# Performance work log

Measured on AMD Instinct MI355X. Metric: run time of the kernel, lower is better.

Reference implementation:

```python
"""One inference step (DEPTH layers) of a Hymba-style hybrid decoder whose mixing width is split into two parallel head groups:
  group A: sliding-window (left window 128) grouped-query attention with learned per-head sinks, ALiBi and QK-norm
  group B: S5-style complex-diagonal state-space layer (64 groups of 16 channels, 64-dim complex state each) + half-GLU
followed by a dense squared-ReLU MLP. The same weights serve a prompt group and a sample group.

Inputs:
  x_prompt      (BATCH, SEQ, D_MODEL)          positions 0..SEQ-1
  x_sample      (DEC_BATCH, DEC_SEQ, D_MODEL)  positions PAST_LEN..PAST_LEN+DEC_SEQ-1
  cache_k       (DEPTH, DEC_BATCH, WINDOW, N_KV_HEADS, HEAD_DIM)  keys of positions PAST_LEN-WINDOW..PAST_LEN-1
  cache_v       (DEPTH, DEC_BATCH, WINDOW, N_KV_HEADS, HEAD_DIM)
  state_ssm_re  (DEPTH, DEC_BATCH, N_SSM_GROUPS, STATE_DIM)  real part of the SSM state after PAST_LEN tokens
  state_ssm_im  (DEPTH, DEC_BATCH, N_SSM_GROUPS, STATE_DIM)  imaginary part
  weights (each with a leading DEPTH axis)
Output tuple:
  y_prompt (BATCH, SEQ, D_MODEL), y_sample (DEC_BATCH, DEC_SEQ, D_MODEL),
  new_cache_k_prompt, new_cache_v_prompt (DEPTH, BATCH, WINDOW, N_KV_HEADS, HEAD_DIM)  last WINDOW rows of the prompt
  new_state_ssm_re_prompt, new_state_ssm_im_prompt (DEPTH, BATCH, N_SSM_GROUPS, STATE_DIM)
  new_cache_k_sample, new_cache_v_sample (DEPTH, DEC_BATCH, WINDOW, N_KV_HEADS, HEAD_DIM)  updated window buffers
  new_state_ssm_re_sample, new_state_ssm_im_sample (DEPTH, DEC_BATCH, N_SSM_GROUPS, STATE_DIM)
"""
import math
import jax, jax.numpy as jnp
from jax import lax

D_MODEL = 2048
BATCH = 8
SEQ = 2048
DEPTH = 1
DEC_BATCH = 128
DEC_SEQ = 4

ATTN_WIDTH = D_MODEL // 2
SSM_WIDTH = D_MODEL - ATTN_WIDTH
HEAD_DIM = 64
N_HEADS = ATTN_WIDTH // HEAD_DIM
N_KV_HEADS = 4
Q_PER_KV = N_HEADS // N_KV_HEADS
KV_WIDTH = N_KV_HEADS * HEAD_DIM
WINDOW = 128
BLOCK = 128
SSM_GROUP = 16
N_SSM_GROUPS = SSM_WIDTH // SSM_GROUP
STATE_DIM = 64
D_FF = 4 * D_MODEL
PROJ_WIDTH = ATTN_WIDTH + 2 * KV_WIDTH + SSM_WIDTH
EPS = 1e-6
NEG_INF = -1e30
DT_MIN = 1e-3
DT_MAX = 1e-1


def rmsnorm(x, g):
    xf = x.astype(jnp.float32)
    r = lax.rsqrt(jnp.mean(xf * xf, axis=-1, keepdims=True) + EPS)
    return (xf * r * g.astype(jnp.float32)).astype(x.dtype)


def alibi_slopes():
    h = jnp.arange(1, N_HEADS + 1, dtype=jnp.float32)
    return jnp.exp2(-8.0 * h / N_HEADS).reshape(N_KV_HEADS, Q_PER_KV)


def split_projection(z):
    n, t = z.shape[:2]
    o1 = ATTN_WIDTH
    o2 = o1 + KV_WIDTH
    o3 = o2 + KV_WIDTH
    q = z[..., :o1].reshape(n, t, N_KV_HEADS, Q_PER_KV, HEAD_DIM)
    k = z[..., o1:o2].reshape(n, t, N_KV_HEADS, HEAD_DIM)
    v = z[..., o2:o3].reshape(n, t, N_KV_HEADS, HEAD_DIM)
    u = z[..., o3:]
    return q, k, v, u


def band_probs(scores, delta, valid, slopes, sinks):
    s = scores - slopes[:, :, None, None] * delta.astype(jnp.float32)
    s = jnp.where(valid, s, NEG_INF)
    sink = sinks[:, :, None]
    m = jnp.maximum(jnp.max(s, axis=-1), sink)
    p = jnp.exp(s - m[..., None])
    denom = jnp.sum(p, axis=-1) + jnp.exp(sink - m)
    return p / denom[..., None]


def prompt_window_attention(q, k, v, slopes, sinks):
    b, s = q.shape[:2]
    nb = s // BLOCK
    qb = q.reshape(b, nb, BLOCK, N_KV_HEADS, Q_PER_KV, HEAD_DIM)
    pad = jnp.zeros((b, BLOCK, N_KV_HEADS, HEAD_DIM), k.dtype)
    kp = jnp.concatenate([pad, k], axis=1).reshape(b, nb + 1, BLOCK, N_KV_HEADS, HEAD_DIM)
    vp = jnp.concatenate([pad, v], axis=1).reshape(b, nb + 1, BLOCK, N_KV_HEADS, HEAD_DIM)
    kb = jnp.concatenate([kp[:, :-1], kp[:, 1:]], axis=2)
    vb = jnp.concatenate([vp[:, :-1], vp[:, 1:]], axis=2)
    scores = jnp.einsum('bnqkrd,bnskd->bnkrqs', qb, kb,
                        preferred_element_type=jnp.float32) * (HEAD_DIM ** -0.5)
    i = jnp.arange(BLOCK)[:, None]
    j = jnp.arange(2 * BLOCK)[None, :]
    delta = i + BLOCK - j
    key_pos = jnp.arange(nb)[:, None, None] * BLOCK - BLOCK + j[None]
    valid = (delta >= 0) & (delta <= WINDOW) & (key_pos >= 0)
    p = band_probs(scores, delta, valid[:, None, None], slopes, sinks)
    out = jnp.einsum('bnkrqs,bnskd->bnqkrd', p.astype(v.dtype), vb)
    return out.reshape(b, s, ATTN_WIDTH)


def sample_window_attention(q, k_new, v_new, cache_k, cache_v, slopes, sinks):
    n, t = q.shape[:2]
    k_all = jnp.concatenate([cache_k.astype(k_new.dtype), k_new], axis=1)
    v_all = jnp.concatenate([cache_v.astype(v_new.dtype), v_new], axis=1)
    scores = jnp.einsum('nqkrd,nskd->nkrqs', q, k_all,
                        preferred_element_type=jnp.float32) * (HEAD_DIM ** -0.5)
    i = jnp.arange(t)[:, None]
    j = jnp.arange(WINDOW + t)[None, :]
    delta = i + WINDOW - j
    valid = (delta >= 0) & (delta <= WINDOW)
    p = band_probs(scores, delta, valid, slopes, sinks)
    out = jnp.einsum('nkrqs,nskd->nqkrd', p.astype(v_all.dtype), v_all)
    return out.reshape(n, t, ATTN_WIDTH), k_all[:, -WINDOW:], v_all[:, -WINDOW:]


def ssm_discretize(A_re, A_im, log_dt, B_re, B_im):
    A = lax.complex(A_re.astype(jnp.float32), A_im.astype(jnp.float32))
    dt = jnp.exp(log_dt.astype(jnp.float32))[:, None]
    A_bar = jnp.exp(A * dt)
    B = lax.complex(B_re.astype(jnp.float32), B_im.astype(jnp.float32))
    B_bar = ((A_bar - 1.0) / A)[..., None] * B
    return A_bar, B_bar


def ssm_combine(e1, e2):
    a1, b1 = e1
    a2, b2 = e2
    return a1 * a2, a2 * b1 + b2


def ssm_mixer(u, h0_re, h0_im, A_bar, B_bar, C_re, C_im, D_skip):
    n, t = u.shape[:2]
    uf = u.astype(jnp.float32).reshape(n, t, N_SSM_GROUPS, SSM_GROUP)
    bu = jnp.einsum('ntgh,gph->ntgp', uf.astype(jnp.complex64), B_bar)
    h0 = lax.complex(h0_re.astype(jnp.float32), h0_im.astype(jnp.float32))
    bu = bu.at[:, 0].add(A_bar * h0)
    a = jnp.broadcast_to(A_bar, bu.shape)
    _, h = lax.associative_scan(ssm_combine, (a, bu), axis=1)
    C = lax.complex(C_re.astype(jnp.float32), C_im.astype(jnp.float32))
    y = jnp.real(jnp.einsum('ntgp,ghp->ntgh', h, C)) \
        + D_skip.astype(jnp.float32).reshape(N_SSM_GROUPS, SSM_GROUP) * uf
    h_last = h[:, -1]
    return y.reshape(n, t, SSM_WIDTH), jnp.real(h_last), jnp.imag(h_last)


def hybrid_layer(x, cache_k, cache_v, h0_re, h0_im, p):
    t = x.shape[1]
    z = rmsnorm(x, p['attn_norm_g']) @ p['w_in']
    q, k, v, u = split_projection(z)
    q = rmsnorm(q, p['q_norm_g'])
    k = rmsnorm(k, p['k_norm_g'])
    slopes = alibi_slopes()
    sinks = p['attn_sinks'].astype(jnp.float32).reshape(N_KV_HEADS, Q_PER_KV)
    if cache_k is None:
        attn = prompt_window_attention(q, k, v, slopes, sinks)
        new_k = k[:, t - WINDOW:]
        new_v = v[:, t - WINDOW:]
    else:
        attn, new_k, new_v = sample_window_attention(q, k, v, cache_k, cache_v, slopes, sinks)
    A_bar, B_bar = ssm_discretize(p['ssm_A_re'], p['ssm_A_im'], p['ssm_log_dt'],
                                  p['ssm_B_re'], p['ssm_B_im'])
    y_ssm, h_re, h_im = ssm_mixer(u, h0_re, h0_im, A_bar, B_bar,
                                  p['ssm_C_re'], p['ssm_C_im'], p['ssm_D'])
    g = jax.nn.gelu(y_ssm)
    ssm_out = (g * jax.nn.sigmoid(g @ p['w_glu'].astype(jnp.float32)
                                  + p['b_glu'].astype(jnp.float32))).astype(x.dtype)
    mix = jnp.concatenate([rmsnorm(attn, p['attn_out_g']),
                           rmsnorm(ssm_out, p['ssm_out_g'])], axis=-1)
    h = x + mix @ p['w_out']
    y = h + jnp.square(jax.nn.relu(rmsnorm(h, p['mlp_norm_g']) @ p['w_mlp_up'])) @ p['w_mlp_down']
    return y, new_k, new_v, h_re.astype(h0_re.dtype), h_im.astype(h0_im.dtype)


def setup_inputs(seed: int = 0) -> dict:
    key = jax.random.key(seed)
    ks = jax.random.split(key, 32)
    f32 = jnp.float32
    nrm = lambda k, shape, s: jax.random.normal(k, shape, f32) * s
    gain = lambda k, shape: 1.0 + 0.05 * jax.random.normal(k, shape, f32)
    L = DEPTH
    G, P, H = N_SSM_GROUPS, STATE_DIM, SSM_GROUP
    a_im_base = math.pi * jnp.arange(P, dtype=f32)
    return {
        'x_prompt': nrm(ks[0], (BATCH, SEQ, D_MODEL), 1.0),
        'x_sample': nrm(ks[1], (DEC_BATCH, DEC_SEQ, D_MODEL), 1.0),
        'cache_k': nrm(ks[2], (L, DEC_BATCH, WINDOW, N_KV_HEADS, HEAD_DIM), 1.0),
        'cache_v': nrm(ks[3], (L, DEC_BATCH, WINDOW, N_KV_HEADS, HEAD_DIM), 1.0),
        'state_ssm_re': nrm(ks[4], (L, DEC_BATCH, G, P), 0.3),
        'state_ssm_im': nrm(ks[5], (L, DEC_BATCH, G, P), 0.3),
        'attn_norm_g': gain(ks[6], (L, D_MODEL)),
        'w_in': nrm(ks[7], (L, D_MODEL, PROJ_WIDTH), D_MODEL ** -0.5),
        'q_norm_g': gain(ks[8], (L, HEAD_DIM)),
        'k_norm_g': gain(ks[9], (L, HEAD_DIM)),
        'attn_sinks': nrm(ks[10], (L, N_HEADS), 1.0),
        'ssm_A_re': -0.5 + 0.01 * jax.random.normal(ks[11], (L, G, P), f32),
        'ssm_A_im': a_im_base + 0.01 * jax.random.normal(ks[12], (L, G, P), f32),
        'ssm_log_dt': jax.random.uniform(ks[13], (L, G), f32, math.log(DT_MIN), math.log(DT_MAX)),
        'ssm_B_re': nrm(ks[14], (L, G, P, H), (2 * H) ** -0.5),
        'ssm_B_im': nrm(ks[15], (L, G, P, H), (2 * H) ** -0.5),
        'ssm_C_re': nrm(ks[16], (L, G, H, P), (2 * P) ** -0.5),
        'ssm_C_im': nrm(ks[17], (L, G, H, P), (2 * P) ** -0.5),
        'ssm_D': nrm(ks[18], (L, SSM_WIDTH), 1.0),
        'w_glu': nrm(ks[19], (L, SSM_WIDTH, SSM_WIDTH), SSM_WIDTH ** -0.5),
        'b_glu': nrm(ks[20], (L, SSM_WIDTH), 0.01),
        'attn_out_g': gain(ks[21], (L, ATTN_WIDTH)),
        'ssm_out_g': gain(ks[22], (L, SSM_WIDTH)),
        'w_out': nrm(ks[23], (L, D_MODEL, D_MODEL), D_MODEL ** -0.5),
        'mlp_norm_g': gain(ks[24], (L, D_MODEL)),
        'w_mlp_up': nrm(ks[25], (L, D_MODEL, D_FF), D_MODEL ** -0.5),
        'w_mlp_down': nrm(ks[26], (L, D_FF, D_MODEL), D_FF ** -0.5),
    }


def reference(x_prompt, x_sample, cache_k, cache_v, state_ssm_re, state_ssm_im,
              attn_norm_g, w_in, q_norm_g, k_norm_g, attn_sinks,
              ssm_A_re, ssm_A_im, ssm_log_dt, ssm_B_re, ssm_B_im, ssm_C_re, ssm_C_im, ssm_D,
              w_glu, b_glu, attn_out_g, ssm_out_g, w_out, mlp_norm_g, w_mlp_up, w_mlp_down):
    xp = x_prompt
    xs = x_sample
    zeros_state = jnp.zeros((x_prompt.shape[0], N_SSM_GROUPS, STATE_DIM), jnp.float32)
    nkp, nvp, nrp, nip = [], [], [], []
    nks, nvs, nrs, nis = [], [], [], []
    for l in range(DEPTH):
        p = dict(attn_norm_g=attn_norm_g[l], w_in=w_in[l], q_norm_g=q_norm_g[l],
                 k_norm_g=k_norm_g[l], attn_sinks=attn_sinks[l],
                 ssm_A_re=ssm_A_re[l], ssm_A_im=ssm_A_im[l], ssm_log_dt=ssm_log_dt[l],
                 ssm_B_re=ssm_B_re[l], ssm_B_im=ssm_B_im[l],
                 ssm_C_re=ssm_C_re[l], ssm_C_im=ssm_C_im[l], ssm_D=ssm_D[l],
                 w_glu=w_glu[l], b_glu=b_glu[l], attn_out_g=attn_out_g[l],
                 ssm_out_g=ssm_out_g[l], w_out=w_out[l], mlp_norm_g=mlp_norm_g[l],
                 w_mlp_up=w_mlp_up[l], w_mlp_down=w_mlp_down[l])
        xp, kp, vp, hrp, hip = hybrid_layer(xp, None, None, zeros_state, zeros_state, p)
        xs, ks_, vs_, hrs, his = hybrid_layer(xs, cache_k[l], cache_v[l],
                                              state_ssm_re[l], state_ssm_im[l], p)
        nkp.append(kp); nvp.append(vp); nrp.append(hrp); nip.append(hip)
        nks.append(ks_); nvs.append(vs_); nrs.append(hrs); nis.append(his)
    return (xp, xs,
            jnp.stack(nkp), jnp.stack(nvp), jnp.stack(nrp), jnp.stack(nip),
            jnp.stack(nks), jnp.stack(nvs), jnp.stack(nrs), jnp.stack(nis))
```

## Files before the change

kernel.hip:

```cpp
#ifndef MK_PER_PHASE
#define MK_PER_PHASE 0
#endif
#include <hip/hip_runtime.h>
#include <hip/hip_cooperative_groups.h>
#include <cstdio>
#include <cstdint>
namespace cg = cooperative_groups;
namespace pg8 {
#define PG8_LAS __attribute__((address_space(3)))
typedef unsigned short bf16_t;
typedef short bf16x8 __attribute__((ext_vector_type(8)));
typedef float f32x4 __attribute__((ext_vector_type(4)));
typedef unsigned u32x4 __attribute__((ext_vector_type(4)));
constexpr int BM = 256, BK = 64, HALF = 128, HTB = HALF * BK * 2  , STAGE_BYTES = 8 * HTB, NXCD = 8, WGM = 8;

__host__ __device__ __forceinline__ int lds_byte(int r, int c) { const int st = (r >> 4) * 2 + (c >> 5), rr = r & 15, cc = c & 31, ob = rr * 64 + cc * 2; return st * 1024 + (ob ^ (((ob >> 9) & 1) << 5)); }
__host__ __device__ __forceinline__ void stage_rc(int b, int& R, int& C) { const int st = b / 1024, sb = b % 1024, swz = sb ^ (((sb >> 9) & 1) << 5); R = (st >> 1) * 16 + swz / 64; C = (st & 1) * 32 + (swz % 64) / 2; }
__host__ __device__ __forceinline__ int perm32(int rho) { const int n = rho >> 4, i = rho & 15; return 8 * (i >> 2) + 4 * n + (i & 3); }

struct Unit { int pm, pn, k0, nt; };
struct Gemm { const bf16_t* A; const bf16_t* Bt; int M, N, K; };

struct StaticOrder {
    int nM, nN, nwg, G, c, ntk;
    __host__ __device__ void init(int M, int N, int G_, int c_, int K) { nM = M / BM; nN = N / BM; nwg = nM * nN; G = G_; c = c_; ntk = K / BK; }
    __host__ __device__ bool next(int i, Unit& u) const {
        const long L = (long)i * G + c; if (L >= nwg) return false;
        int wgid = (int)L; { const int q = nwg / NXCD, r = nwg % NXCD, xcd = wgid % NXCD, off = wgid / NXCD; wgid = (xcd < r ? xcd * (q + 1) : r * (q + 1) + (xcd - r) * q) + off; }
        const int nig = WGM * nN, gid = wgid / nig, fm = gid * WGM, gsz = (nM - fm) < WGM ? (nM - fm) : WGM;
        u.pm = fm + ((wgid % nig) % gsz); u.pn = (wgid % nig) / gsz; u.k0 = 0; u.nt = ntk; return true;
    }
    __device__ __forceinline__ void a_ready(const Unit&) const {}
    __device__ __forceinline__ void done(const Unit&) const {}
};

__device__ __forceinline__ unsigned cvt_pk_bf16(float lo, float hi) { unsigned r; asm volatile("v_cvt_pk_bf16_f32 %0, %1, %2" : "=v"(r) : "v"(lo), "v"(hi)); return r; }
typedef float f32x2 __attribute__((ext_vector_type(2)));
__device__ __forceinline__ float bf_lo(unsigned w) { return __uint_as_float(w << 16); }
__device__ __forceinline__ float bf_hi(unsigned w) { return __uint_as_float(w & 0xffff0000u); }
template <int ACT> struct EpiStoreBf16 {
    static constexpr bool PERM = true, AFTER_DRAIN = false;
    bf16_t* O; int ldc;
    __device__ __forceinline__ void operator()(const f32x4 (&acc)[2][2][4][2], const Unit& u, int wr, int wc, int fr, int fq) const {
        const int row0 = u.pm * BM + wr * 64 + fr; const int col0 = u.pn * BM + wc * 32 + 8 * fq;
#pragma unroll
        for (int ai = 0; ai < 2; ++ai)
#pragma unroll
            for (int m = 0; m < 4; ++m) { bf16_t* rowp = O + (size_t)(row0 + ai * HALF + m * 16) * ldc + col0;
#pragma unroll
                for (int bj = 0; bj < 2; ++bj) { f32x4 v0 = acc[ai][bj][m][0], v1 = acc[ai][bj][m][1];
                    if (ACT == 2) {
#pragma unroll
                        for (int i = 0; i < 4; ++i) { const float a = fmaxf(v0[i], 0.f), b = fmaxf(v1[i], 0.f); v0[i] = a * a; v1[i] = b * b; } }
                    u32x4 w; w.x = cvt_pk_bf16(v0[0], v0[1]); w.y = cvt_pk_bf16(v0[2], v0[3]); w.z = cvt_pk_bf16(v1[0], v1[1]); w.w = cvt_pk_bf16(v1[2], v1[3]);
                    *(u32x4*)(rowp + bj * HALF) = w; } }
    }
};
struct EpiGlu {
    static constexpr bool PERM = true, AFTER_DRAIN = false;
    const bf16_t* Gm; bf16_t* O; const float* bias;
    __device__ __forceinline__ void operator()(const f32x4 (&acc)[2][2][4][2], const Unit& u, int wr, int wc, int fr, int fq) const {
        const int row0 = u.pm * BM + wr * 64 + fr; const int col0 = u.pn * BM + wc * 32 + 8 * fq;
#pragma unroll
        for (int bj = 0; bj < 2; ++bj) { const f32x4 b0 = *(const f32x4*)(bias + col0 + bj * HALF), b1 = *(const f32x4*)(bias + col0 + bj * HALF + 4);
#pragma unroll
            for (int ai = 0; ai < 2; ++ai)
#pragma unroll
                for (int m = 0; m < 4; ++m) { const size_t off = (size_t)(row0 + ai * HALF + m * 16) * 1024 + col0 + bj * HALF;
                    const u32x4 gw = *(const u32x4*)(Gm + off);
                    const f32x4 a0 = acc[ai][bj][m][0] + b0, a1 = acc[ai][bj][m][1] + b1;
                    float g[8] = {bf_lo(gw.x), bf_hi(gw.x), bf_lo(gw.y), bf_hi(gw.y), bf_lo(gw.z), bf_hi(gw.z), bf_lo(gw.w), bf_hi(gw.w)};
                    float o[8];
#pragma unroll
                    for (int i = 0; i < 4; ++i) { o[i] = g[i] / (1.f + __expf(-a0[i])); o[4 + i] = g[4 + i] / (1.f + __expf(-a1[i])); }
                    u32x4 w; w.x = cvt_pk_bf16(o[0], o[1]); w.y = cvt_pk_bf16(o[2], o[3]); w.z = cvt_pk_bf16(o[4], o[5]); w.w = cvt_pk_bf16(o[6], o[7]);
                    *(u32x4*)(O + off) = w; } }
    }
};
struct EpiHres {
    static constexpr bool PERM = false, AFTER_DRAIN = false;
    const float* xp; const float* xs; float* Y; bf16_t* HG; const float* gm; float* rowss;
    __device__ __forceinline__ void operator()(const f32x4 (&acc)[2][2][4][2], const Unit& u, int wr, int wc, int fr, int fq) const {
        typedef unsigned u32x2v __attribute__((ext_vector_type(2)));
        const int colb = u.pn * BM + wc * 32 + 4 * fq;
#pragma unroll
        for (int ai = 0; ai < 2; ++ai)
#pragma unroll
            for (int m = 0; m < 4; ++m) { const int row = u.pm * BM + ai * HALF + wr * 64 + m * 16 + fr;
                const float* xrow = row < 16384 ? xp + (size_t)row * 2048 : xs + (size_t)(row - 16384) * 2048;
                float ss = 0.f;
#pragma unroll
                for (int bj = 0; bj < 2; ++bj)
#pragma unroll
                    for (int n = 0; n < 2; ++n) { const int col = colb + bj * HALF + n * 16;
                        const f32x4 xv = *(const f32x4*)(xrow + col); const f32x4 gv = *(const f32x4*)(gm + col);
                        const f32x4 h = xv + acc[ai][bj][m][n];
                        *(f32x4*)(Y + (size_t)row * 2048 + col) = h;
                        ss += (h[0] * h[0] + h[1] * h[1]) + (h[2] * h[2] + h[3] * h[3]);
                        u32x2v w; w.x = cvt_pk_bf16(h[0] * gv[0], h[1] * gv[1]); w.y = cvt_pk_bf16(h[2] * gv[2], h[3] * gv[3]);
                        *(u32x2v*)(HG + (size_t)row * 2048 + col) = w; }
                ss += __shfl_xor(ss, 16); ss += __shfl_xor(ss, 32);
                if (fq == 0) unsafeAtomicAdd(rowss + row, ss); }
    }
};
struct EpiDown {
    static constexpr bool PERM = false, AFTER_DRAIN = false;
    float* Y; const float* rowss;
    __device__ __forceinline__ void operator()(const f32x4 (&acc)[2][2][4][2], const Unit& u, int wr, int wc, int fr, int fq) const {
        const int colb = u.pn * BM + wc * 32 + 4 * fq;
#pragma unroll
        for (int ai = 0; ai < 2; ++ai)
#pragma unroll
            for (int m = 0; m < 4; ++m) { const int row = u.pm * BM + ai * HALF + wr * 64 + m * 16 + fr;
                const float ssr = __hip_atomic_load(rowss + row, __ATOMIC_RELAXED, __HIP_MEMORY_SCOPE_AGENT);
                const float r2 = 1.0f / (ssr * (1.0f / 2048.0f) + 1e-6f);
#pragma unroll
                for (int bj = 0; bj < 2; ++bj)
#pragma unroll
                    for (int n = 0; n < 2; ++n) { float* p = Y + (size_t)row * 2048 + colb + bj * HALF + n * 16; const f32x4 h = *(const f32x4*)p; *(f32x4*)p = h + acc[ai][bj][m][n] * r2; } }
    }
};
struct EpiPartial {
    static constexpr bool PERM = false, AFTER_DRAIN = false;
    float* P; int kper;
    __device__ __forceinline__ void operator()(const f32x4 (&acc)[2][2][4][2], const Unit& u, int wr, int wc, int fr, int fq) const {
        const int colb = u.pn * BM + wc * 32 + 4 * fq; float* base = P + (size_t)(u.k0 / kper) * (512 * 2048);
#pragma unroll
        for (int ai = 0; ai < 2; ++ai)
#pragma unroll
            for (int m = 0; m < 4; ++m) { const int row = (u.pm - 64) * BM + ai * HALF + wr * 64 + m * 16 + fr;
#pragma unroll
                for (int bj = 0; bj < 2; ++bj)
#pragma unroll
                    for (int n = 0; n < 2; ++n) *(f32x4*)(base + (size_t)row * 2048 + colb + bj * HALF + n * 16) = acc[ai][bj][m][n]; }
    }
};
template <int NN  , int NS  , int NTK  > struct SampleSplitOrder {
    int G, c;
    __device__ __forceinline__ void init(int G_, int c_) { G = G_; c = c_; }
    __device__ __forceinline__ bool next(int i, Unit& u) const {
        const int item = i * G + c; if (item >= 2 * NN * NS) return false;
        const int t = item / NS, s = item % NS; u.pm = 64 + t / NN; u.pn = t % NN; u.nt = NTK / NS; u.k0 = s * (NTK / NS) * BK; return true;
    }
    __device__ __forceinline__ void a_ready(const Unit&) const {}
    __device__ __forceinline__ void done(const Unit&) const {}
};

template <class Epi, class Sched, bool ALIGN_EPI = false, bool SP2 = false>
__device__ __forceinline__ void gemm_phase(PG8_LAS unsigned char* lds, const Gemm g, const Sched& S, const Epi& E) {
    int tid_ = threadIdx.x; asm volatile("" : "+v"(tid_));
    const int tid = tid_, wid = __builtin_amdgcn_readfirstlane(tid >> 6), lane = tid & 63, wr = wid >> 2, wc = wid & 3, fr = lane & 15, fq = lane >> 4;
    const int K = g.K; int nt;
    unsigned voffA[2], voffB[2];
#pragma unroll
    for (int i = 0; i < 2; ++i) { int R, C; stage_rc(tid * 16 + i * 8192, R, C); const int Rb = Epi::PERM ? ((R & ~31) + perm32(R & 31)) : R;
        voffA[i] = (unsigned)(R * K + C) * 2u; voffB[i] = (unsigned)(Rb * K + C) * 2u; }
    const size_t kstep = (size_t)(BK * 2);
    const size_t hstep = (size_t)HALF * K * 2;
    const size_t tstep = 2 * hstep;
    const unsigned ldsw = (unsigned)wid * 1024u;
    const int aoff = lds_byte(wr * 64 + fr, fq * 8), boff = lds_byte(wc * 32 + fr, fq * 8);
#define PG8_SA(b, h) (((b) * 2 + (h)) * HTB)
#define PG8_SB(b, h) ((4 + (b) * 2 + (h)) * HTB)
#define PG8_STAGE(bufoff, gbase, voff) do { _Pragma("unroll") for (int _i = 0; _i < 2; ++_i) \
        __builtin_amdgcn_global_load_lds((const unsigned*)((const char*)(gbase) + (voff)[_i]), (PG8_LAS unsigned*)(lds + (bufoff) + ldsw + _i * 8192), 16, 0, 0); } while (0)
#define PG8_LDA(dst, b, h) do { _Pragma("unroll") for (int m = 0; m < 4; ++m) _Pragma("unroll") for (int k = 0; k < 2; ++k) dst[m][k] = *(const PG8_LAS bf16x8*)(lds + PG8_SA(b, h) + aoff + m * 2048 + k * 1024); } while (0)
#define PG8_LDB(dst, b, h) do { _Pragma("unroll") for (int n = 0; n < 2; ++n) _Pragma("unroll") for (int k = 0; k < 2; ++k) dst[n][k] = *(const PG8_LAS bf16x8*)(lds + PG8_SB(b, h) + boff + n * 2048 + k * 1024); } while (0)
#define PG8_MMA(ai, bj, At, Bt) do { __builtin_amdgcn_s_setprio(1); _Pragma("unroll") for (int m = 0; m < 4; ++m) _Pragma("unroll") for (int n = 0; n < 2; ++n) _Pragma("unroll") for (int k = 0; k < 2; ++k) \
        acc[ai][bj][m][n] = __builtin_amdgcn_mfma_f32_16x16x32_bf16(Bt[n][k], At[m][k], acc[ai][bj][m][n], 0, 0, 0); __builtin_amdgcn_s_setprio(0); } while (0)
#define PG8_WAIT_V(n) asm volatile("s_waitcnt vmcnt(" #n ")" ::: "memory")
#define PG8_WAIT_L(n) asm volatile("s_waitcnt lgkmcnt(" #n ")" ::: "memory")
#define PG8_BAR __builtin_amdgcn_s_barrier()
#define PG8_SCHED __builtin_amdgcn_sched_barrier(0)
    Unit cur, nxt; int ui = 0;
    if (!S.next(0, cur)) return;
    nt = cur.nt;
    f32x4 acc[2][2][4][2];
#pragma unroll
    for (int a = 0; a < 2; ++a)
#pragma unroll
        for (int b = 0; b < 2; ++b)
#pragma unroll
            for (int m = 0; m < 4; ++m)
#pragma unroll
                for (int n = 0; n < 2; ++n) acc[a][b][m][n] = (f32x4){0.f, 0.f, 0.f, 0.f};
    bf16x8 At[4][2], B0[2][2], B1[2][2];
    const char* cA = (const char*)g.A + (size_t)cur.pm * tstep + (size_t)cur.k0 * 2; const char* cB = (const char*)g.Bt + (size_t)cur.pn * tstep + (size_t)cur.k0 * 2;
    S.a_ready(cur);
    if constexpr (SP2) {
        PG8_STAGE(PG8_SB(0, 0), cB, voffB); PG8_STAGE(PG8_SB(0, 1), cB + hstep, voffB); PG8_STAGE(PG8_SA(0, 0), cA, voffA); PG8_STAGE(PG8_SA(0, 1), cA + hstep, voffA);
        if (wr == 1) PG8_BAR;
        PG8_WAIT_V(2); PG8_BAR;
        PG8_STAGE(PG8_SB(1, 0), cB + kstep, voffB); PG8_STAGE(PG8_SA(1, 0), cA + kstep, voffA); PG8_STAGE(PG8_SB(1, 1), cB + hstep + kstep, voffB);
        PG8_WAIT_V(6); PG8_BAR;
    } else {
        PG8_STAGE(PG8_SB(0, 0), cB, voffB); PG8_STAGE(PG8_SA(0, 0), cA, voffA); PG8_STAGE(PG8_SB(0, 1), cB + hstep, voffB); PG8_STAGE(PG8_SA(0, 1), cA + hstep, voffA);
        if (wr == 1) PG8_BAR;
        PG8_WAIT_V(4); PG8_BAR;
        PG8_STAGE(PG8_SB(1, 0), cB + kstep, voffB); PG8_STAGE(PG8_SA(1, 0), cA + kstep, voffA); PG8_STAGE(PG8_SB(1, 1), cB + hstep + kstep, voffB);
        PG8_WAIT_V(6); PG8_BAR;
    }
    for (;;) {
        const bool has_next = S.next(ui + 1, nxt);
        const char* nA = has_next ? (const char*)g.A + (size_t)nxt.pm * tstep + (size_t)nxt.k0 * 2 : cA; const char* nB = has_next ? (const char*)g.Bt + (size_t)nxt.pn * tstep + (size_t)nxt.k0 * 2 : cB;
        for (int t = 0; t < nt; t += 2) {
            const bool last = (t == nt - 2);
            const char* a1 = cA + (size_t)(t + 1) * kstep;
            const char* a2 = last ? nA : cA + (size_t)(t + 2) * kstep; const char* b2 = last ? nB : cB + (size_t)(t + 2) * kstep;
            const char* a3 = a2 + kstep; const char* b3 = b2 + kstep;
            if (last && has_next) S.a_ready(nxt);
            if constexpr (SP2) {
            PG8_LDB(B0, 0, 0); PG8_LDB(B1, 0, 1); PG8_SCHED; PG8_LDA(At, 0, 0); PG8_STAGE(PG8_SA(1, 1), a1 + hstep, voffA);
            PG8_WAIT_V(8); PG8_WAIT_L(0); PG8_BAR; PG8_MMA(0, 0, At, B0); PG8_MMA(0, 1, At, B1); PG8_BAR; PG8_SCHED;
            PG8_LDA(At, 0, 1); PG8_STAGE(PG8_SB(0, 0), b2, voffB); PG8_STAGE(PG8_SB(0, 1), b2 + hstep, voffB); PG8_STAGE(PG8_SA(0, 0), a2, voffA);
            PG8_WAIT_V(8); PG8_WAIT_L(0); PG8_BAR; PG8_MMA(1, 0, At, B0); PG8_MMA(1, 1, At, B1); PG8_BAR; PG8_SCHED;
            PG8_LDB(B0, 1, 0); PG8_LDB(B1, 1, 1); PG8_SCHED; PG8_LDA(At, 1, 0); PG8_STAGE(PG8_SA(0, 1), a2 + hstep, voffA);
            PG8_WAIT_V(8); PG8_WAIT_L(0); PG8_BAR; PG8_MMA(0, 0, At, B0); PG8_MMA(0, 1, At, B1); PG8_BAR; PG8_SCHED;
            PG8_LDA(At, 1, 1); PG8_STAGE(PG8_SB(1, 0), b3, voffB); PG8_STAGE(PG8_SB(1, 1), b3 + hstep, voffB); PG8_STAGE(PG8_SA(1, 0), a3, voffA);
            PG8_WAIT_V(8); PG8_WAIT_L(0); PG8_BAR; PG8_MMA(1, 0, At, B0); PG8_MMA(1, 1, At, B1); PG8_BAR; PG8_SCHED;
            } else {
            PG8_LDB(B0, 0, 0); PG8_SCHED; PG8_LDA(At, 0, 0); PG8_STAGE(PG8_SA(1, 1), a1 + hstep, voffA);
            PG8_WAIT_L(8); PG8_BAR; PG8_WAIT_L(0); PG8_MMA(0, 0, At, B0); PG8_BAR; PG8_SCHED;
            PG8_LDB(B1, 0, 1); PG8_STAGE(PG8_SB(0, 0), b2, voffB);
            PG8_BAR; PG8_WAIT_L(0); PG8_MMA(0, 1, At, B1); PG8_BAR;
            PG8_LDA(At, 0, 1); PG8_STAGE(PG8_SA(0, 0), a2, voffA);
            PG8_BAR; PG8_WAIT_L(0); PG8_MMA(1, 0, At, B0); PG8_BAR; PG8_SCHED;
            PG8_STAGE(PG8_SB(0, 1), b2 + hstep, voffB);
            PG8_WAIT_V(6); PG8_BAR; PG8_MMA(1, 1, At, B1); PG8_BAR;
            PG8_LDB(B0, 1, 0); PG8_SCHED; PG8_LDA(At, 1, 0); PG8_STAGE(PG8_SA(0, 1), a2 + hstep, voffA);
            PG8_WAIT_L(8); PG8_BAR; PG8_WAIT_L(0); PG8_MMA(0, 0, At, B0); PG8_BAR; PG8_SCHED;
            PG8_LDB(B1, 1, 1); PG8_STAGE(PG8_SB(1, 0), b3, voffB);
            PG8_BAR; PG8_WAIT_L(0); PG8_MMA(0, 1, At, B1); PG8_BAR;
            PG8_LDA(At, 1, 1); PG8_STAGE(PG8_SA(1, 0), a3, voffA);
            PG8_BAR; PG8_WAIT_L(0); PG8_MMA(1, 0, At, B0); PG8_BAR; PG8_SCHED;
            PG8_STAGE(PG8_SB(1, 1), b3 + hstep, voffB);
            PG8_WAIT_V(6); PG8_BAR; PG8_MMA(1, 1, At, B1); PG8_BAR;
            }
        }
        if constexpr (ALIGN_EPI) { if (wr == 0) PG8_BAR; }
        if constexpr (!Epi::AFTER_DRAIN) { E(acc, cur, wr, wc, fr, fq); S.done(cur); }
        if (!has_next) break;
#pragma unroll
        for (int a = 0; a < 2; ++a)
#pragma unroll
            for (int b = 0; b < 2; ++b)
#pragma unroll
                for (int m = 0; m < 4; ++m)
#pragma unroll
                    for (int n = 0; n < 2; ++n) acc[a][b][m][n] = (f32x4){0.f, 0.f, 0.f, 0.f};
        cur = nxt; cA = nA; cB = nB; ++ui; nt = cur.nt;
        if constexpr (ALIGN_EPI) { if (wr == 1) PG8_BAR; }
    }
    PG8_WAIT_V(0);
    if constexpr (!ALIGN_EPI) { if (wr == 0) PG8_BAR; }
    PG8_BAR;
    if constexpr (Epi::AFTER_DRAIN) { E.fused(acc, cur, wr, wc, fr, fq, lds, wid, lane); S.done(cur); }
#undef PG8_SA
#undef PG8_SB
#undef PG8_STAGE
#undef PG8_LDA
#undef PG8_LDB
#undef PG8_MMA
#undef PG8_WAIT_V
#undef PG8_WAIT_L
#undef PG8_BAR
#undef PG8_SCHED
}
}

#define LAS __attribute__((address_space(3)))
typedef unsigned short bf16;
typedef unsigned v4u __attribute__((ext_vector_type(4)));
typedef unsigned v2u __attribute__((ext_vector_type(2)));
typedef float f32x4 __attribute__((ext_vector_type(4)));
typedef float f32x16 __attribute__((ext_vector_type(16)));
typedef float f32x2 __attribute__((ext_vector_type(2)));
typedef short bf16x8 __attribute__((ext_vector_type(8)));

#ifndef MK_PER_PHASE
#define MK_PER_PHASE 0
#endif
constexpr int NPHASE = 9;
constexpr int NWAVES = 8, NTHR = 512;
constexpr int MP = 16384, MS = 512, MT = MP + MS;
constexpr int DM = 2048, PW = 2560, AW = 1024, SWD = 1024, FF = 8192;
constexpr float EPSN = 1e-6f, LOG2E = 1.4426950408889634f;
constexpr int LDS_PHASE = 152576;
constexpr int LDS_BYTES = LDS_PHASE + 64;

constexpr size_t MiB = 1u << 20;
constexpr size_t WS_CTL = 0, CTL_ZERO_BYTES = 128 * 1024, WS_BAR = 96 * 1024;
constexpr size_t WS_WIN = 1 * MiB, WS_WGLU = 11 * MiB, WS_WOUT = 13 * MiB, WS_WUP = 21 * MiB, WS_WDN = 53 * MiB;
constexpr size_t WS_WSF = 85 * MiB, WS_WHF = 89 * MiB, WS_TF = 93 * MiB, WS_LAM = 94 * MiB + 512 * 1024, WS_LAM16 = WS_LAM + 32768, WS_BBAR = WS_LAM + 65536;
constexpr size_t WS_HG = 96 * MiB;
constexpr size_t WS_PART = WS_HG;
constexpr size_t WS_ACT = 162 * MiB;
constexpr size_t WS_XN = 162 * MiB, WS_Z = 228 * MiB, WS_ATT = 311 * MiB, WS_G = 344 * MiB, WS_SO = 377 * MiB, WS_MIX = 410 * MiB, WS_END = 476 * MiB;

constexpr size_t O_Y = 0, O_KP = (size_t)MT * DM, O_VP = O_KP + 262144, O_RP = O_VP + 262144, O_IP = O_RP + 32768, O_KS = O_IP + 32768,
                 O_VS = O_KS + 4194304, O_RS = O_VS + 4194304, O_IS = O_RS + 524288, O_END = O_IS + 524288;

struct Args { const float* in[27]; float* out; unsigned char* ws; int ph_lo, ph_hi; };
enum { I_XP = 0, I_XS, I_CK, I_CV, I_SR, I_SI, I_ANG, I_WIN, I_QG, I_KG, I_SINK, I_ARE, I_AIM, I_LDT, I_BRE, I_BIM, I_CRE, I_CIM, I_D, I_WGLU, I_BGLU,
       I_AOG, I_SOG, I_WOUT, I_MNG, I_WUP, I_WDN };

__device__ __forceinline__ unsigned pk2(float lo, float hi) { unsigned r; asm("v_cvt_pk_bf16_f32 %0, %1, %2" : "=v"(r) : "v"(lo), "v"(hi)); return r; }
__device__ __forceinline__ unsigned f2bf(float f) { return pk2(f, 0.f) & 0xffffu; }
__device__ __forceinline__ float bflo(unsigned w) { return __uint_as_float(w << 16); }
__device__ __forceinline__ float bfhi(unsigned w) { return __uint_as_float(w & 0xffff0000u); }
__device__ __forceinline__ float wave_sum(float v) {
#pragma unroll
    for (int o = 1; o < 64; o <<= 1) v += __shfl_xor(v, o);
    return v;
}
__device__ __forceinline__ int crow(int r, int hi) { return (r & 3) + 8 * (r >> 2) + 4 * hi; }
__device__ __forceinline__ float gelu_tanh(float y) { const float z = 1.5957691216057308f * (y + 0.044715f * y * y * y); return y / (1.f + __expf(-z)); }

__device__ __forceinline__ void p0_transpose_item(const float* W, int K, int N, bf16* WT, LAS float* scr, int item, int lane) {
    const int nblk = N / 32, kb = item / nblk, nb = item % nblk, k0 = 64 * kb, n0 = 32 * nb;
    f32x4 v[8];
#pragma unroll
    for (int i = 0; i < 8; ++i) v[i] = *(const f32x4*)(W + (size_t)(k0 + 8 * i + (lane >> 3)) * N + n0 + 4 * (lane & 7));
#pragma unroll
    for (int i = 0; i < 8; ++i) { LAS float* d = scr + (8 * i + (lane >> 3)) * 33 + 4 * (lane & 7); d[0] = v[i].x; d[1] = v[i].y; d[2] = v[i].z; d[3] = v[i].w; }
    asm volatile("s_waitcnt lgkmcnt(0)" ::: "memory");
    const int c = lane & 7;
#pragma unroll
    for (int j = 0; j < 4; ++j) { const int n = (lane >> 3) + 8 * j; const LAS float* s = scr + (8 * c) * 33 + n;
        v4u o; o.x = pk2(s[0 * 33], s[1 * 33]); o.y = pk2(s[2 * 33], s[3 * 33]); o.z = pk2(s[4 * 33], s[5 * 33]); o.w = pk2(s[6 * 33], s[7 * 33]);
        *(v4u*)(WT + (size_t)(n0 + n) * K + k0 + 8 * c) = o; }
    asm volatile("s_waitcnt lgkmcnt(0)" ::: "memory");
}
struct cpx { float re, im; };
__device__ __forceinline__ cpx cmul(cpx a, cpx b) { return {a.re * b.re - a.im * b.im, a.re * b.im + a.im * b.re}; }
__device__ __forceinline__ cpx lam_pow(float a, float th, int n) { const float e = expf((float)n * a), x = (float)n * th; return {e * cosf(x), e * sinf(x)}; }
__device__ __forceinline__ cpx zoh_coef(float are, float aim, float dt) {
    const float a = dt * are, th = dt * aim, em1 = expm1f(a), s = sinf(th), c = cosf(th), sh = sinf(0.5f * th);
    const float nr = em1 * c - 2.f * sh * sh, ni = (em1 + 1.f) * s, den = are * are + aim * aim;
    return {(nr * are + ni * aim) / den, (ni * are - nr * aim) / den};
}

__device__ __forceinline__ void p0_prologue(const Args& A, LAS unsigned char* lds, int vcu, int G, int tid, int wave, int lane) {
    unsigned char* ws = A.ws;
    LAS float* scr = (LAS float*)(lds + wave * 8448);
    const int gw = vcu * NWAVES + wave, NGW = G * NWAVES;
    constexpr int I_1 = (DM / 64) * (PW / 32);
    for (int it = gw; it < I_1; it += NGW) p0_transpose_item(A.in[I_WIN], DM, PW, (bf16*)(ws + WS_WIN), scr, it, lane);
    {
        f32x4 gv[8];
#pragma unroll
        for (int j = 0; j < 8; ++j) gv[j] = ((const f32x4*)A.in[I_ANG])[lane + 64 * j];
        bf16* XN = (bf16*)(ws + WS_XN);
        for (int m = gw; m < MT; m += NGW) {
            const float* xrow = m < MP ? A.in[I_XP] + (size_t)m * DM : A.in[I_XS] + (size_t)(m - MP) * DM;
            f32x4 v[8]; float s = 0.f;
#pragma unroll
            for (int j = 0; j < 8; ++j) { v[j] = ((const f32x4*)xrow)[lane + 64 * j]; s += (v[j].x * v[j].x + v[j].y * v[j].y) + (v[j].z * v[j].z + v[j].w * v[j].w); }
            const float r = rsqrtf(wave_sum(s) * (1.f / DM) + EPSN);
            v2u* o8 = (v2u*)(XN + (size_t)m * DM) + lane;
#pragma unroll
            for (int j = 0; j < 8; ++j) { v2u w; w.x = pk2(v[j].x * r * gv[j].x, v[j].y * r * gv[j].y); w.y = pk2(v[j].z * r * gv[j].z, v[j].w * r * gv[j].w); o8[64 * j] = w; }
        }
    }
    const float* Are = A.in[I_ARE]; const float* Aim = A.in[I_AIM]; const float* Ldt = A.in[I_LDT];
    const float* Bre = A.in[I_BRE]; const float* Bim = A.in[I_BIM]; const float* Cre = A.in[I_CRE]; const float* Cim = A.in[I_CIM];
    const int gt = vcu * NTHR + tid, NT = G * NTHR;
    for (int idx = gt; idx < 4096; idx += NT) {
        const int g = idx >> 6, p = idx & 63; const float dt = expf(Ldt[g]), are = Are[idx], aim = Aim[idx];
        const cpx l1 = lam_pow(dt * are, dt * aim, 1), l16 = lam_pow(dt * are, dt * aim, 16), cf = zoh_coef(are, aim, dt);
        ((float2*)(ws + WS_LAM))[idx] = make_float2(l1.re, l1.im); ((float2*)(ws + WS_LAM16))[idx] = make_float2(l16.re, l16.im);
#pragma unroll 4
        for (int ch = 0; ch < 16; ++ch) { const cpx b = cmul(cf, cpx{Bre[idx * 16 + ch], Bim[idx * 16 + ch]}); ((float2*)(ws + WS_BBAR))[(g * 16 + ch) * 64 + p] = make_float2(b.re, b.im); }
    }
    for (int idx = gt; idx < 64 * 4 * 16 * 64; idx += NT) {
        const int l = idx & 63, s = (idx >> 6) & 15, rt = (idx >> 10) & 3, g = idx >> 12, r32 = l & 31, hi = l >> 5;
        const int m = 32 * rt + r32, p = m & 63, part = m >> 6, gp = g * 64 + p; const float dt = expf(Ldt[g]), are = Are[gp], aim = Aim[gp];
        const cpx w = cmul(lam_pow(dt * are, dt * aim, 15 - s), zoh_coef(are, aim, dt));
        float v[8];
#pragma unroll
        for (int j = 0; j < 8; ++j) { const int ch = 8 * hi + j; const float br = Bre[gp * 16 + ch], bi = Bim[gp * 16 + ch]; v[j] = part ? (w.re * bi + w.im * br) : (w.re * br - w.im * bi); }
        v4u o; o.x = pk2(v[0], v[1]); o.y = pk2(v[2], v[3]); o.z = pk2(v[4], v[5]); o.w = pk2(v[6], v[7]);
        ((v4u*)(ws + WS_WSF))[idx] = o;
    }
    for (int idx = gt; idx < 64 * 8 * 8 * 64; idx += NT) {
        const int l = idx & 63, kb = (idx >> 6) & 7, tt = (idx >> 9) & 7, g = idx >> 12, r32 = l & 31, hi = l >> 5;
        const int ti = r32 >> 4, chp = r32 & 15, tl = 2 * tt + ti; const float dt = expf(Ldt[g]);
        float v[8];
#pragma unroll
        for (int jp = 0; jp < 4; ++jp) { const int p = 8 * kb + 4 * hi + jp, gp = g * 64 + p;
            const cpx w = cmul(cpx{Cre[(g * 16 + chp) * 64 + p], Cim[(g * 16 + chp) * 64 + p]}, lam_pow(dt * Are[gp], dt * Aim[gp], tl + 1));
            v[2 * jp] = w.re; v[2 * jp + 1] = -w.im; }
        v4u o; o.x = pk2(v[0], v[1]); o.y = pk2(v[2], v[3]); o.z = pk2(v[4], v[5]); o.w = pk2(v[6], v[7]);
        ((v4u*)(ws + WS_WHF))[idx] = o;
    }
    __syncthreads();
    for (int g2 = vcu; g2 < 32; g2 += G) {
        LAS f32x2* pw = (LAS f32x2*)lds;
        LAS f32x2* cf = (LAS f32x2*)(lds + 16384);
        if (tid < 128) { const int gs = tid >> 6, p = tid & 63, gp = (2 * g2 + gs) * 64 + p; const float dt = expf(Ldt[2 * g2 + gs]), are = Are[gp], aim = Aim[gp];
            const cpx c1 = zoh_coef(are, aim, dt); cf[gs * 64 + p] = f32x2{c1.re, c1.im};
#pragma unroll 1
            for (int lag = 0; lag < 16; ++lag) { const cpx w = lam_pow(dt * are, dt * aim, lag); pw[(gs * 16 + lag) * 64 + p] = f32x2{w.re, w.im}; } }
        __syncthreads();
        {
            const int gs = tid >> 8, chp = (tid >> 4) & 15, ch = tid & 15, g = 2 * g2 + gs;
            float acc[16];
#pragma unroll
            for (int l = 0; l < 16; ++l) acc[l] = 0.f;
            for (int p = 0; p < 64; ++p) { const f32x2 c2 = cf[gs * 64 + p];
                const cpx q = cmul(cmul(cpx{Cre[(g * 16 + chp) * 64 + p], Cim[(g * 16 + chp) * 64 + p]}, cpx{c2.x, c2.y}), cpx{Bre[(g * 64 + p) * 16 + ch], Bim[(g * 64 + p) * 16 + ch]});
#pragma unroll
                for (int l = 0; l < 16; ++l) { const f32x2 w = pw[(gs * 16 + l) * 64 + p]; acc[l] += q.re * w.x - q.im * w.y; } }
            bf16* TF = (bf16*)(ws + WS_TF) + (size_t)g * 17 * 512;
            const int hi2 = ch >> 3, j = ch & 7;
#pragma unroll
            for (int l = 0; l < 16; ++l) { const unsigned short v = (unsigned short)f2bf(acc[l]);
                TF[(l * 64 + 32 * hi2 + 16 + chp) * 8 + j] = v;
                if (l < 15) TF[((l + 1) * 64 + 32 * hi2 + chp) * 8 + j] = v; }
            TF[(0 * 64 + 32 * hi2 + chp) * 8 + j] = 0;
            TF[(16 * 64 + 32 * hi2 + chp) * 8 + j] = 0; TF[(16 * 64 + 32 * hi2 + 16 + chp) * 8 + j] = 0;
        }
        __syncthreads();
    }
}

constexpr int KLS = 72, VTS = 264;
constexpr int LDS_K = 0, LDS_VT = 256 * KLS * 2;

__device__ __forceinline__ void attn_qtile(const LAS bf16* Kl, const LAS bf16* Vt, int kt0, const bf16x8 (&qf)[4], int iq, float slope2, float sink2, int jmin,
                                           f32x16 (&o)[2], float& inv_denom, int r32, int hi) {
    f32x16 S[5];
#pragma unroll
    for (int t5 = 0; t5 < 5; ++t5) {
        S[t5] = f32x16{};
#pragma unroll
        for (int d0 = 0; d0 < 4; ++d0) { const bf16x8 kf = *(const LAS bf16x8*)(Kl + (32 * (kt0 + t5) + r32) * KLS + 16 * d0 + 8 * hi); S[t5] = __builtin_amdgcn_mfma_f32_32x32x16_bf16(kf, qf[d0], S[t5], 0, 0, 0); }
    }
    float mx = sink2;
#pragma unroll
    for (int t5 = 0; t5 < 5; ++t5)
#pragma unroll
        for (int r = 0; r < 16; ++r) { const int j = 32 * (kt0 + t5) + crow(r, hi), delta = iq + 128 - j; const bool valid = (delta >= 0) && (delta <= 128) && (j >= jmin);
            const float s = valid ? S[t5][r] - slope2 * (float)delta : -1e30f; S[t5][r] = s; mx = fmaxf(mx, s); }
    mx = fmaxf(mx, __shfl_xor(mx, 32));
    float sum = 0.f;
#pragma unroll
    for (int t5 = 0; t5 < 5; ++t5)
#pragma unroll
        for (int r = 0; r < 16; ++r) { const float p = __builtin_amdgcn_exp2f(S[t5][r] - mx); sum += p; S[t5][r] = p; }
    sum += __shfl_xor(sum, 32);
    inv_denom = 1.0f / (sum + __builtin_amdgcn_exp2f(sink2 - mx));
    o[0] = f32x16{}; o[1] = f32x16{};
#pragma unroll
    for (int t5 = 0; t5 < 5; ++t5)
#pragma unroll
        for (int s2 = 0; s2 < 2; ++s2) {
            v4u pw; pw.x = pk2(S[t5][8 * s2 + 0], S[t5][8 * s2 + 1]); pw.y = pk2(S[t5][8 * s2 + 2], S[t5][8 * s2 + 3]); pw.z = pk2(S[t5][8 * s2 + 4], S[t5][8 * s2 + 5]); pw.w = pk2(S[t5][8 * s2 + 6], S[t5][8 * s2 + 7]);
            const bf16x8 pf = __builtin_bit_cast(bf16x8, pw);
#pragma unroll
            for (int dt = 0; dt < 2; ++dt) { const LAS bf16* vr = Vt + (32 * dt + r32) * VTS + 32 * (kt0 + t5) + 16 * s2 + 4 * hi;
                const v2u lo = *(const LAS v2u*)vr, hh = *(const LAS v2u*)(vr + 8); v4u vw; vw.x = lo.x; vw.y = lo.y; vw.z = hh.x; vw.w = hh.y;
                o[dt] = __builtin_amdgcn_mfma_f32_32x32x16_bf16(__builtin_bit_cast(bf16x8, vw), pf, o[dt], 0, 0, 0); }
        }
}
__device__ __forceinline__ void attn_qtile_fast(const LAS bf16* Kl, const LAS bf16* Vt, int kt0, const bf16x8 (&qf)[4], int iq, float slope2, float sink2,
                                                f32x16 (&o)[2], float& inv_denom, int r32, int hi) {
    f32x16 S[5];
    const float sbase = slope2 * (float)(4 * hi);
#pragma unroll
    for (int t5 = 0; t5 < 5; ++t5) {
        S[t5] = f32x16{};
#pragma unroll
        for (int d0 = 0; d0 < 4; ++d0) { const bf16x8 kf = *(const LAS bf16x8*)(Kl + (32 * (kt0 + t5) + r32) * KLS + 16 * d0 + 8 * hi); S[t5] = __builtin_amdgcn_mfma_f32_32x32x16_bf16(kf, qf[d0], S[t5], 0, 0, 0); }
    }
    const int D0 = iq + 128 - 32 * kt0 - 4 * hi, lo = D0 - 128;
    const float sinkp = sink2 + slope2 * (float)(iq + 128 - 32 * kt0);
    float m0 = -1e30f;
#pragma unroll
    for (int t5 = 0; t5 < 5; ++t5)
#pragma unroll
        for (int r = 0; r < 16; ++r) { const int off = 32 * t5 + (r & 3) + 8 * (r >> 2);
            float s = fmaf(slope2, (float)off, S[t5][r]);
            if (t5 == 0) s = (off >= lo) ? s : -1e30f;
            if (t5 == 4) s = (off <= D0) ? s : -1e30f;
            S[t5][r] = s; m0 = fmaxf(m0, s); }
    const float mloc = m0 + sbase;
    const float mx = fmaxf(sinkp, fmaxf(mloc, __shfl_xor(mloc, 32))), mxl = mx - sbase;
    float sum = 0.f;
#pragma unroll
    for (int t5 = 0; t5 < 5; ++t5)
#pragma unroll
        for (int r = 0; r < 16; ++r) { const float p = __builtin_amdgcn_exp2f(S[t5][r] - mxl); sum += p; S[t5][r] = p; }
    sum += __shfl_xor(sum, 32);
    inv_denom = 1.0f / (sum + __builtin_amdgcn_exp2f(sinkp - mx));
    o[0] = f32x16{}; o[1] = f32x16{};
#pragma unroll
    for (int t5 = 0; t5 < 5; ++t5)
#pragma unroll
        for (int s2 = 0; s2 < 2; ++s2) {
            v4u pw; pw.x = pk2(S[t5][8 * s2 + 0], S[t5][8 * s2 + 1]); pw.y = pk2(S[t5][8 * s2 + 2], S[t5][8 * s2 + 3]); pw.z = pk2(S[t5][8 * s2 + 4], S[t5][8 * s2 + 5]); pw.w = pk2(S[t5][8 * s2 + 6], S[t5][8 * s2 + 7]);
            const bf16x8 pf = __builtin_bit_cast(bf16x8, pw);
#pragma unroll
            for (int dt = 0; dt < 2; ++dt) { const LAS bf16* vr = Vt + (32 * dt + r32) * VTS + 32 * (kt0 + t5) + 16 * s2 + 4 * hi;
                const v2u lo2 = *(const LAS v2u*)vr, hh = *(const LAS v2u*)(vr + 8); v4u vw; vw.x = lo2.x; vw.y = lo2.y; vw.z = hh.x; vw.w = hh.y;
                o[dt] = __builtin_amdgcn_mfma_f32_32x32x16_bf16(__builtin_bit_cast(bf16x8, vw), pf, o[dt], 0, 0, 0); }
        }
}
__device__ __forceinline__ void stage_kv_from_z(const bf16* zrow, int kvh, int half, bool valid, LAS bf16* Kl, LAS bf16* Vt, int row, const float* gk, float* outk, float* outv) {
    v4u kw[4], vw[4];
#pragma unroll
    for (int i = 0; i < 4; ++i) { kw[i] = v4u{0u, 0u, 0u, 0u}; vw[i] = v4u{0u, 0u, 0u, 0u}; }
    if (valid) {
#pragma unroll
        for (int i = 0; i < 4; ++i) { kw[i] = *(const v4u*)(zrow + 1024 + kvh * 64 + 32 * half + 8 * i); vw[i] = *(const v4u*)(zrow + 1280 + kvh * 64 + 32 * half + 8 * i); }
    }
    float kf[32]; float ss = 0.f;
#pragma unroll
    for (int i = 0; i < 4; ++i) { kf[8 * i + 0] = bflo(kw[i].x); kf[8 * i + 1] = bfhi(kw[i].x); kf[8 * i + 2] = bflo(kw[i].y); kf[8 * i + 3] = bfhi(kw[i].y);
        kf[8 * i + 4] = bflo(kw[i].z); kf[8 * i + 5] = bfhi(kw[i].z); kf[8 * i + 6] = bflo(kw[i].w); kf[8 * i + 7] = bfhi(kw[i].w); }
#pragma unroll
    for (int i = 0; i < 32; ++i) ss += kf[i] * kf[i];
    ss += __shfl_xor(ss, 1);
    const float rk = rsqrtf(ss * (1.f / 64.f) + EPSN);
#pragma unroll
    for (int i = 0; i < 32; ++i) kf[i] = kf[i] * rk * gk[32 * half + i];
#pragma unroll
    for (int i = 0; i < 4; ++i) { v4u w; w.x = pk2(kf[8 * i], kf[8 * i + 1]); w.y = pk2(kf[8 * i + 2], kf[8 * i + 3]); w.z = pk2(kf[8 * i + 4], kf[8 * i + 5]); w.w = pk2(kf[8 * i + 6], kf[8 * i + 7]);
        *(LAS v4u*)(Kl + row * KLS + 32 * half + 8 * i) = w; }
#pragma unroll
    for (int i = 0; i < 4; ++i) { const unsigned ww[4] = {vw[i].x, vw[i].y, vw[i].z, vw[i].w};
#pragma unroll
        for (int q = 0; q < 4; ++q) { Vt[(32 * half + 8 * i + 2 * q) * VTS + row] = (bf16)(ww[q] & 0xffffu); Vt[(32 * half + 8 * i + 2 * q + 1) * VTS + row] = (bf16)(ww[q] >> 16); } }
    if (outk) {
#pragma unroll
        for (int i = 0; i < 8; ++i) ((f32x4*)(outk + 32 * half))[i] = f32x4{kf[4 * i], kf[4 * i + 1], kf[4 * i + 2], kf[4 * i + 3]};
#pragma unroll
        for (int i = 0; i < 4; ++i) { ((f32x4*)(outv + 32 * half))[2 * i] = f32x4{bflo(vw[i].x), bfhi(vw[i].x), bflo(vw[i].y), bfhi(vw[i].y)};
            ((f32x4*)(outv + 32 * half))[2 * i + 1] = f32x4{bflo(vw[i].z), bfhi(vw[i].z), bflo(vw[i].w), bfhi(vw[i].w)}; }
    }
}
__device__ __forceinline__ void load_q_raw(const bf16* zrow, int h, int hi, v4u (&qw)[4]) {
#pragma unroll
    for (int d0 = 0; d0 < 4; ++d0) qw[d0] = *(const v4u*)(zrow + h * 64 + 16 * d0 + 8 * hi);
}
__device__ __forceinline__ void finish_qfrags(const v4u (&qw)[4], const float* gq, bf16x8 (&qf)[4], int hi) {
    float ss = 0.f;
#pragma unroll
    for (int d0 = 0; d0 < 4; ++d0) {
        const float a0 = bflo(qw[d0].x), a1 = bfhi(qw[d0].x), a2 = bflo(qw[d0].y), a3 = bfhi(qw[d0].y), a4 = bflo(qw[d0].z), a5 = bfhi(qw[d0].z), a6 = bflo(qw[d0].w), a7 = bfhi(qw[d0].w);
        ss += (a0 * a0 + a1 * a1) + (a2 * a2 + a3 * a3) + (a4 * a4 + a5 * a5) + (a6 * a6 + a7 * a7); }
    ss += __shfl_xor(ss, 32);
    const float rq = rsqrtf(ss * (1.f / 64.f) + EPSN) * (0.125f * LOG2E);
#pragma unroll
    for (int d0 = 0; d0 < 4; ++d0) { const float* g = gq + 16 * d0 + 8 * hi; v4u w;
        w.x = pk2(bflo(qw[d0].x) * rq * g[0], bfhi(qw[d0].x) * rq * g[1]); w.y = pk2(bflo(qw[d0].y) * rq * g[2], bfhi(qw[d0].y) * rq * g[3]);
        w.z = pk2(bflo(qw[d0].z) * rq * g[4], bfhi(qw[d0].z) * rq * g[5]); w.w = pk2(bflo(qw[d0].w) * rq * g[6], bfhi(qw[d0].w) * rq * g[7]);
        qf[d0] = __builtin_bit_cast(bf16x8, w); }
}
__device__ __forceinline__ void load_qfrags(const bf16* zrow, int h, const float* gq, bf16x8 (&qf)[4], int hi) { v4u qw[4]; load_q_raw(zrow, h, hi, qw); finish_qfrags(qw, gq, qf, hi); }
__device__ __forceinline__ void store_attn_out(bf16* orow  , const f32x16 (&o)[2], float inv, int hi) {
#pragma unroll
    for (int dt = 0; dt < 2; ++dt)
#pragma unroll
        for (int r4 = 0; r4 < 4; ++r4) { v2u w; w.x = pk2(o[dt][4 * r4] * inv, o[dt][4 * r4 + 1] * inv); w.y = pk2(o[dt][4 * r4 + 2] * inv, o[dt][4 * r4 + 3] * inv);
            *(v2u*)(orow + 32 * dt + 8 * r4 + 4 * hi) = w; }
}

__device__ __forceinline__ void attn_prompt_unit(const Args& A, LAS unsigned char* lds, int b, int kvh, int qb, int tid, int wave, int lane) {
    LAS bf16* Kl = (LAS bf16*)(lds + LDS_K); LAS bf16* Vt = (LAS bf16*)(lds + LDS_VT);
    const bf16* Z = (const bf16*)(A.ws + WS_Z); bf16* ATT = (bf16*)(A.ws + WS_ATT);
    const int r32 = lane & 31, hi = lane >> 5;
    const int h = kvh * 4 + (wave >> 1);
    const int tok0 = b * 2048 + qb * 128 + 64 * (wave & 1) + r32;
    v4u qw0[4], qw1[4];
    load_q_raw(Z + (size_t)tok0 * PW, h, hi, qw0); load_q_raw(Z + (size_t)(tok0 + 32) * PW, h, hi, qw1);
    {
        const int row = tid >> 1, half = tid & 1, tok = (qb - 1) * 128 + row; const bool valid = tok >= 0;
        const bf16* zrow = Z + (size_t)(b * 2048 + (valid ? tok : 0)) * PW;
        float* outk = nullptr; float* outv = nullptr;
        if (qb == 15 && row >= 128) { const size_t o = ((size_t)(b * 128 + row - 128) * 4 + kvh) * 64; outk = A.out + O_KP + o; outv = A.out + O_VP + o; }
        stage_kv_from_z(zrow, kvh, half, valid, Kl, Vt, row, A.in[I_KG], outk, outv);
    }
    __syncthreads();
    const float slope2 = exp2f(-0.5f * (float)(h + 1)) * LOG2E, sink2 = A.in[I_SINK][h] * LOG2E;
#pragma unroll 1
    for (int jj = 0; jj < 2; ++jj) {
        const int jq = 2 * (wave & 1) + jj, tok = tok0 + 32 * jj;
        v4u qs[4];
#pragma unroll
        for (int d0 = 0; d0 < 4; ++d0) qs[d0] = jj ? qw1[d0] : qw0[d0];
        bf16x8 qf[4]; finish_qfrags(qs, A.in[I_QG], qf, hi);
        f32x16 o[2]; float inv;
        if (qb == 0) attn_qtile(Kl, Vt, jq, qf, 32 * jq + r32, slope2, sink2, 128, o, inv, r32, hi);
        else attn_qtile_fast(Kl, Vt, jq, qf, 32 * jq + r32, slope2, sink2, o, inv, r32, hi);
        store_attn_out(ATT + (size_t)tok * AW + h * 64, o, inv, hi);
    }
    __syncthreads();
}
__device__ __forceinline__ void attn_sample_unit(const Args& A, LAS unsigned char* lds, int n, int kvh, int tid, int wave, int lane) {
    LAS bf16* Kl = (LAS bf16*)(lds + LDS_K); LAS bf16* Vt = (LAS bf16*)(lds + LDS_VT);
    const bf16* Z = (const bf16*)(A.ws + WS_Z); bf16* ATT = (bf16*)(A.ws + WS_ATT);
    const int r32 = lane & 31, hi = lane >> 5;
    {
        const int row = tid >> 2, qt = tid & 3; const size_t src = ((size_t)(n * 128 + row) * 4 + kvh) * 64 + 16 * qt;
        f32x4 kv[4], vv[4];
#pragma unroll
        for (int i = 0; i < 4; ++i) { kv[i] = ((const f32x4*)(A.in[I_CK] + src))[i]; vv[i] = ((const f32x4*)(A.in[I_CV] + src))[i]; }
#pragma unroll
        for (int i = 0; i < 2; ++i) { v4u w; w.x = pk2(kv[2 * i].x, kv[2 * i].y); w.y = pk2(kv[2 * i].z, kv[2 * i].w); w.z = pk2(kv[2 * i + 1].x, kv[2 * i + 1].y); w.w = pk2(kv[2 * i + 1].z, kv[2 * i + 1].w);
            *(LAS v4u*)(Kl + row * KLS + 16 * qt + 8 * i) = w; }
#pragma unroll
        for (int i = 0; i < 4; ++i) { Vt[(16 * qt + 4 * i + 0) * VTS + row] = (bf16)f2bf(vv[i].x); Vt[(16 * qt + 4 * i + 1) * VTS + row] = (bf16)f2bf(vv[i].y);
            Vt[(16 * qt + 4 * i + 2) * VTS + row] = (bf16)f2bf(vv[i].z); Vt[(16 * qt + 4 * i + 3) * VTS + row] = (bf16)f2bf(vv[i].w); }
        if (row >= 4) { const size_t dst = ((size_t)(n * 128 + row - 4) * 4 + kvh) * 64 + 16 * qt;
#pragma unroll
            for (int i = 0; i < 4; ++i) { ((f32x4*)(A.out + O_KS + dst))[i] = kv[i]; ((f32x4*)(A.out + O_VS + dst))[i] = vv[i]; } }
        for (int idx = tid; idx < 28 * 64; idx += NTHR) { const int r = 132 + (idx >> 6), c = idx & 63; Kl[r * KLS + c] = 0; Vt[c * VTS + r] = 0; }
        if (tid < 8) {
            const int t = tid >> 1, half = tid & 1; const size_t o = ((size_t)(n * 128 + 124 + t) * 4 + kvh) * 64;
            stage_kv_from_z(Z + (size_t)(MP + 4 * n + t) * PW, kvh, half, true, Kl, Vt, 128 + t, A.in[I_KG], A.out + O_KS + o, A.out + O_VS + o);
        }
    }
    __syncthreads();
    if (wave == 0) {
        const int t = r32 & 3, rr = (r32 >> 2) & 3, h = kvh * 4 + rr, tok = MP + 4 * n + t;
        const float slope2 = exp2f(-0.5f * (float)(h + 1)) * LOG2E, sink2 = A.in[I_SINK][h] * LOG2E;
        bf16x8 qf[4]; load_qfrags(Z + (size_t)tok * PW, h, A.in[I_QG], qf, hi);
        f32x16 o[2]; float inv;
        attn_qtile_fast(Kl, Vt, 0, qf, t, slope2, sink2, o, inv, r32, hi);
        if (r32 < 16) store_attn_out(ATT + (size_t)tok * AW + h * 64, o, inv, hi);
    }
    __syncthreads();
}

constexpr int US = 264, ES = 132;
constexpr int LDS_U = 0, LDS_E = 128 * US * 2, LDS_TF = LDS_E + 128 * ES * 4, LDS_SSM_END = LDS_TF + 17 * 1024;
__device__ __forceinline__ void ssm_prompt_unit(const Args& A, LAS unsigned char* lds, int b, int g, int tid, int wave, int lane) {
    LAS bf16* U = (LAS bf16*)(lds + LDS_U); LAS float* E = (LAS float*)(lds + LDS_E); LAS unsigned char* TFl = lds + LDS_TF;
    const int r32 = lane & 31, hi = lane >> 5, w4 = wave & 3, ctp = wave >> 2;
    const bf16* Zu = (const bf16*)(A.ws + WS_Z) + (size_t)(b * 2048) * PW + 1536 + 16 * g;
    {
        v4u uv[8], tv[3];
#pragma unroll
        for (int i = 0; i < 8; ++i) { const int q = tid + 512 * i, t = q >> 1, h = q & 1; uv[i] = *(const v4u*)(Zu + (size_t)t * PW + 8 * h); }
        const v4u* tfg = (const v4u*)(A.ws + WS_TF) + (size_t)g * 17 * 64;
#pragma unroll
        for (int i = 0; i < 3; ++i) { const int q = tid + 512 * i; tv[i] = q < 17 * 64 ? tfg[q] : v4u{0u, 0u, 0u, 0u}; }
#pragma unroll
        for (int i = 0; i < 8; ++i) { const int q = tid + 512 * i, t = q >> 1, h = q & 1; *(LAS v4u*)(U + (t >> 4) * US + (t & 15) * 16 + 8 * h) = uv[i]; }
#pragma unroll
        for (int i = 0; i < 3; ++i) { const int q = tid + 512 * i; if (q < 17 * 64) *(LAS v4u*)(TFl + q * 16) = tv[i]; }
    }
    bf16x8 wf[16];
    {   const bf16x8* wsf = (const bf16x8*)(A.ws + WS_WSF) + (size_t)((g * 4 + w4) * 16) * 64 + lane;
#pragma unroll
        for (int s = 0; s < 16; ++s) wf[s] = wsf[s * 64]; }
    __syncthreads();
    const LAS bf16* u0p = U + (32 * (2 * ctp) + r32) * US + 8 * hi; const LAS bf16* u1p = U + (32 * (2 * ctp + 1) + r32) * US + 8 * hi;
    {
        f32x16 e0 = f32x16{}, e1 = f32x16{};
#pragma unroll
        for (int s = 0; s < 16; ++s) { const bf16x8 u0 = *(const LAS bf16x8*)(u0p + s * 16), u1 = *(const LAS bf16x8*)(u1p + s * 16);
            e0 = __builtin_amdgcn_mfma_f32_32x32x16_bf16(wf[s], u0, e0, 0, 0, 0); e1 = __builtin_amdgcn_mfma_f32_32x32x16_bf16(wf[s], u1, e1, 0, 0, 0); }
#pragma unroll
        for (int r = 0; r < 16; ++r) { const int m = 32 * w4 + crow(r, hi); E[(32 * (2 * ctp) + r32) * ES + m] = e0[r]; E[(32 * (2 * ctp + 1) + r32) * ES + m] = e1[r]; }
    }
    const int ttA = w4, ttB = 7 - w4;
    asm volatile("" ::: "memory");
    bf16x8 whA[8], whB[8];
    {   const bf16x8* pa = (const bf16x8*)(A.ws + WS_WHF) + (size_t)((g * 8 + ttA) * 8) * 64 + lane; const bf16x8* pb = (const bf16x8*)(A.ws + WS_WHF) + (size_t)((g * 8 + ttB) * 8) * 64 + lane;
#pragma unroll
        for (int kb = 0; kb < 8; ++kb) { whA[kb] = pa[kb * 64]; whB[kb] = pb[kb * 64]; } }
    __syncthreads();
    if (wave == 0) {
        const float2 l16 = ((const float2*)(A.ws + WS_LAM16))[g * 64 + lane];
        float hr = 0.f, hm = 0.f;
#pragma unroll 8
        for (int c = 0; c < 128; ++c) { const float er = E[c * ES + lane], ei = E[c * ES + 64 + lane];
            E[c * ES + lane] = __uint_as_float(pk2(hr, hm));
            const float nr = l16.x * hr - l16.y * hm + er, ni = l16.x * hm + l16.y * hr + ei; hr = nr; hm = ni; }
        A.out[O_RP + (size_t)(b * 64 + g) * 64 + lane] = hr; A.out[O_IP + (size_t)(b * 64 + g) * 64 + lane] = hm;
    }
    __syncthreads();
    {
        f32x16 aA0 = f32x16{}, aA1 = f32x16{}, aB0 = f32x16{}, aB1 = f32x16{};
        const LAS unsigned char* tfl = TFl + lane * 16;
#pragma unroll 4
        for (int s = 0; s < 16; ++s) {
            if (s <= 2 * ttB + 1) {
                const bf16x8 u0 = *(const LAS bf16x8*)(u0p + s * 16), u1 = *(const LAS bf16x8*)(u1p + s * 16);
                const bf16x8 tB = *(const LAS bf16x8*)(tfl + (2 * ttB - s + 1) * 1024);
                aB0 = __builtin_amdgcn_mfma_f32_32x32x16_bf16(tB, u0, aB0, 0, 0, 0); aB1 = __builtin_amdgcn_mfma_f32_32x32x16_bf16(tB, u1, aB1, 0, 0, 0);
                if (s <= 2 * ttA + 1) { const bf16x8 tA = *(const LAS bf16x8*)(tfl + (2 * ttA - s + 1) * 1024);
                    aA0 = __builtin_amdgcn_mfma_f32_32x32x16_bf16(tA, u0, aA0, 0, 0, 0); aA1 = __builtin_amdgcn_mfma_f32_32x32x16_bf16(tA, u1, aA1, 0, 0, 0); }
            }
        }
        const LAS bf16* h0p = (const LAS bf16*)(E + (32 * (2 * ctp) + r32) * ES) + 8 * hi; const LAS bf16* h1p = (const LAS bf16*)(E + (32 * (2 * ctp + 1) + r32) * ES) + 8 * hi;
#pragma unroll
        for (int kb = 0; kb < 8; ++kb) {
            const bf16x8 h0 = *(const LAS bf16x8*)(h0p + 16 * kb), h1 = *(const LAS bf16x8*)(h1p + 16 * kb);
            aA0 = __builtin_amdgcn_mfma_f32_32x32x16_bf16(whA[kb], h0, aA0, 0, 0, 0); aA1 = __builtin_amdgcn_mfma_f32_32x32x16_bf16(whA[kb], h1, aA1, 0, 0, 0);
            aB0 = __builtin_amdgcn_mfma_f32_32x32x16_bf16(whB[kb], h0, aB0, 0, 0, 0); aB1 = __builtin_amdgcn_mfma_f32_32x32x16_bf16(whB[kb], h1, aB1, 0, 0, 0);
        }
        bf16* Gm = (bf16*)(A.ws + WS_G);
        const float* Dk = A.in[I_D] + 16 * g;
#define SSM_EPI(acc, tt, ct) do { _Pragma("unroll") for (int r4 = 0; r4 < 4; ++r4) { const int ti = r4 >> 1, ch0 = 8 * (r4 & 1) + 4 * hi, cc = 32 * (ct) + r32, tok = 16 * cc + 2 * (tt) + ti; \
            const v2u uw = *(const LAS v2u*)(U + cc * US + (2 * (tt) + ti) * 16 + ch0); const f32x4 dv = *(const f32x4*)(Dk + ch0); \
            const float y0 = acc[4 * r4 + 0] + dv.x * bflo(uw.x), y1 = acc[4 * r4 + 1] + dv.y * bfhi(uw.x), y2 = acc[4 * r4 + 2] + dv.z * bflo(uw.y), y3 = acc[4 * r4 + 3] + dv.w * bfhi(uw.y); \
            v2u w; w.x = pk2(gelu_tanh(y0), gelu_tanh(y1)); w.y = pk2(gelu_tanh(y2), gelu_tanh(y3)); \
            *(v2u*)(Gm + (size_t)(b * 2048 + tok) * SWD + 16 * g + ch0) = w; } } while (0)
        SSM_EPI(aA0, ttA, 2 * ctp); SSM_EPI(aA1, ttA, 2 * ctp + 1); SSM_EPI(aB0, ttB, 2 * ctp); SSM_EPI(aB1, ttB, 2 * ctp + 1);
#undef SSM_EPI
    }
    __syncthreads();
}
__device__ __forceinline__ void ssm_sample_wave(const Args& A, LAS unsigned char* lds, int gw  , int ngw, int wave, int lane) {
    LAS float* Cr = (LAS float*)(lds + wave * 8192); LAS float* Ci = Cr + 1024; LAS float* hs = (LAS float*)(lds + 65536 + wave * 2048);
    const bf16* Z = (const bf16*)(A.ws + WS_Z);
    const int tl = lane >> 4, cl = lane & 15;
    for (int g = gw & 63; g < 64; g += 64) {
        {   const f32x4* cre = (const f32x4*)(A.in[I_CRE] + (size_t)g * 1024); const f32x4* cim = (const f32x4*)(A.in[I_CIM] + (size_t)g * 1024);
#pragma unroll
            for (int i = 0; i < 4; ++i) { const int q4 = lane + 64 * i, chp = q4 >> 4, p0 = (q4 & 15) * 4; const f32x4 a = cre[q4], c = cim[q4];
                Cr[(p0 + 0) * 16 + chp] = a.x; Cr[(p0 + 1) * 16 + chp] = a.y; Cr[(p0 + 2) * 16 + chp] = a.z; Cr[(p0 + 3) * 16 + chp] = a.w;
                Ci[(p0 + 0) * 16 + chp] = c.x; Ci[(p0 + 1) * 16 + chp] = c.y; Ci[(p0 + 2) * 16 + chp] = c.z; Ci[(p0 + 3) * 16 + chp] = c.w; } }
        const float2 lam = ((const float2*)(A.ws + WS_LAM))[g * 64 + lane];
        float2 bb[16];
#pragma unroll
        for (int ch = 0; ch < 16; ++ch) bb[ch] = ((const float2*)(A.ws + WS_BBAR))[(g * 16 + ch) * 64 + lane];
        const float dsk = A.in[I_D][16 * g + cl];
        for (int n = gw >> 6; n < 128; n += ngw >> 6) {
            float hr = A.in[I_SR][(size_t)(n * 64 + g) * 64 + lane], hm = A.in[I_SI][(size_t)(n * 64 + g) * 64 + lane];
            const unsigned short ub = Z[(size_t)(MP + 4 * n + tl) * PW + 1536 + 16 * g + cl];
            const float uval = __uint_as_float((unsigned)ub << 16);
#pragma unroll
            for (int t = 0; t < 4; ++t) {
                float br = 0.f, bi = 0.f;
#pragma unroll
                for (int ch = 0; ch < 16; ++ch) { const float u = __shfl(uval, t * 16 + ch); br += bb[ch].x * u; bi += bb[ch].y * u; }
                const float nr = lam.x * hr - lam.y * hm + br, ni = lam.x * hm + lam.y * hr + bi; hr = nr; hm = ni;
                hs[(t * 2 + 0) * 64 + lane] = hr; hs[(t * 2 + 1) * 64 + lane] = hm;
            }
            A.out[O_RS + (size_t)(n * 64 + g) * 64 + lane] = hr; A.out[O_IS + (size_t)(n * 64 + g) * 64 + lane] = hm;
            float y = 0.f;
#pragma unroll 4
            for (int p = 0; p < 64; p += 4) { const f32x4 h4 = *(const LAS f32x4*)(hs + (tl * 2 + 0) * 64 + p), g4 = *(const LAS f32x4*)(hs + (tl * 2 + 1) * 64 + p);
                y += (Cr[(p + 0) * 16 + cl] * h4.x - Ci[(p + 0) * 16 + cl] * g4.x) + (Cr[(p + 1) * 16 + cl] * h4.y - Ci[(p + 1) * 16 + cl] * g4.y)
                   + (Cr[(p + 2) * 16 + cl] * h4.z - Ci[(p + 2) * 16 + cl] * g4.z) + (Cr[(p + 3) * 16 + cl] * h4.w - Ci[(p + 3) * 16 + cl] * g4.w); }
            y += dsk * uval;
            ((bf16*)(A.ws + WS_G))[(size_t)(MP + 4 * n + tl) * SWD + 16 * g + cl] = (bf16)f2bf(gelu_tanh(y));
        }
    }
}

__device__ __forceinline__ void convert_two(const float* W1, int K1, int N1, bf16* T1, const float* W2, int K2, int N2, bf16* T2, LAS unsigned char* lds, int w, int nw, int wave, int lane) {
    LAS float* scr = (LAS float*)(lds + wave * 8448);
    const int i1 = (K1 / 64) * (N1 / 32), i2 = (K2 / 64) * (N2 / 32);
    for (int it = w * NWAVES + wave; it < i1 + i2; it += nw * NWAVES) {
        if (it < i1) p0_transpose_item(W1, K1, N1, T1, scr, it, lane); else p0_transpose_item(W2, K2, N2, T2, scr, it - i1, lane);
    }
}
#define XB_TMO      128
#define XB_XCNT(j)  (256  + 64 * (j))
#define XB_XSUB(j)  (1280 + 64 * (j))
#define XB_XGEN(j)  (2304 + 64 * (j))
#define XB_TOP      3328
#define XB_TOPGEN   3392
#define XCD_BAR_WORDS 3456
#define XB_SPIN_CAP (1u << 18)

__device__ __forceinline__ unsigned xb_ld(unsigned* p)              { return __hip_atomic_load(p, __ATOMIC_RELAXED, __HIP_MEMORY_SCOPE_AGENT); }
__device__ __forceinline__ unsigned xb_add(unsigned* p, unsigned v) { return __hip_atomic_fetch_add(p, v, __ATOMIC_RELAXED, __HIP_MEMORY_SCOPE_AGENT); }
__device__ __forceinline__ unsigned xb_xcc_id() { return (unsigned)__builtin_amdgcn_s_getreg((3 << 11) | 20) & 0xFu; }
#define XB_SPIN(cond, bar) do { unsigned _sp = 0; while (cond) { __builtin_amdgcn_s_sleep(1); \
    if ((++_sp & 255u) == 0u) { if (xb_ld(&(bar)[XB_TMO])) break; if (_sp > XB_SPIN_CAP) { atomicAdd(&(bar)[XB_TMO], 1u); break; } } } } while (0)

struct XcdBarrier {
    unsigned* bar; unsigned x;
    volatile LAS unsigned* st;
};

__device__ __forceinline__ XcdBarrier xcd_barrier_post(unsigned* bar, volatile LAS unsigned* st) {
    XcdBarrier b; b.bar = bar; b.x = xb_xcc_id(); b.st = st;
    if (threadIdx.x == 0) (void)xb_add(&bar[XB_XCNT(b.x)], 1u);
    return b;
}
__device__ __forceinline__ void xcd_barrier_complete(unsigned* bar, unsigned x, unsigned& nloc, unsigned& nx) {
    const unsigned G = gridDim.x * gridDim.y * gridDim.z;
    unsigned sum, cnt, mine, sp = 0u;
    for (;;) {
        sum = 0u; cnt = 0u; mine = 0u;
#pragma unroll
        for (unsigned j = 0; j < 16; ++j) { const unsigned c = xb_ld(&bar[XB_XCNT(j)]); sum += c; cnt += (c > 0u) ? 1u : 0u; mine = (j == x) ? c : mine; }
        if (sum == G) break;
        __builtin_amdgcn_s_sleep(1);
        if ((++sp & 255u) == 0u) { if (xb_ld(&bar[XB_TMO])) break; if (sp > XB_SPIN_CAP) { atomicAdd(&bar[XB_TMO], 1u); break; } }
    }
    nloc = mine > 0u ? mine : 1u; nx = cnt > 0u ? cnt : 1u;
}

__device__ __forceinline__ void xcd_barrier(const XcdBarrier& b) {
    asm volatile("s_waitcnt vmcnt(0)" ::: "memory");
    __syncthreads();
    if (threadIdx.x == 0) {
        unsigned* bar = b.bar;
        __builtin_amdgcn_s_waitcnt(0);
        unsigned nloc = b.st[0], nx = b.st[1];
        if (nloc == 0u) { xcd_barrier_complete(bar, b.x, nloc, nx); b.st[0] = nloc; b.st[1] = nx; }
        const unsigned old = xb_add(&bar[XB_XSUB(b.x)], 1u);
        const unsigned gen = old / nloc;
        if (old + 1u == (gen + 1u) * nloc) {
            __builtin_amdgcn_fence(__ATOMIC_RELEASE, "agent");
            asm volatile("s_waitcnt vmcnt(0)" ::: "memory");
            const unsigned og = xb_add(&bar[XB_TOP], 1u);
            const unsigned tg = og / nx;
            if (og + 1u == (tg + 1u) * nx) xb_add(&bar[XB_TOPGEN], 1u);
            else XB_SPIN(xb_ld(&bar[XB_TOPGEN]) == tg, bar);
            __builtin_amdgcn_fence(__ATOMIC_ACQUIRE, "agent");
            xb_add(&bar[XB_XGEN(b.x)], 1u);
            asm volatile("s_waitcnt vmcnt(0)" ::: "memory");
        } else {
            XB_SPIN(xb_ld(&bar[XB_XGEN(b.x)]) == gen, bar);
            __builtin_amdgcn_fence(__ATOMIC_ACQUIRE, "agent");
            asm volatile("s_waitcnt vmcnt(0)" ::: "memory");
        }
    }
    __syncthreads();
}

template <int LO, int HI> __device__ __forceinline__ void fwd_body(const Args& A) {
    extern __shared__ __attribute__((aligned(16))) unsigned char lds_raw[];
    LAS unsigned char* lds = (LAS unsigned char*)lds_raw;
    const int tid = threadIdx.x, lane = tid & 63, wave = __builtin_amdgcn_readfirstlane(tid >> 6);
    const int G = gridDim.x, bx = blockIdx.x, vcu = (G % 8 == 0) ? (bx % 8) * (G / 8) + bx / 8 : bx;
    unsigned char* ws = A.ws;
#define IN(k) (LO <= (k) && (k) < HI)
    volatile LAS unsigned* bst = (volatile LAS unsigned*)(lds + LDS_PHASE);
    if (tid == 0) { bst[0] = 0u; bst[1] = 0u; }
    __syncthreads();
    XcdBarrier bar; bar.bar = (unsigned*)(ws + WS_BAR); bar.x = 0; bar.st = bst;
    if (HI - LO > 1) bar = xcd_barrier_post((unsigned*)(ws + WS_BAR), bst);
#define SEAM(k) do { if (IN(k) && IN((k) + 1)) { if ((k) == 0) cg::this_grid().sync(); else xcd_barrier(bar); } } while (0)
    using namespace pg8;
#ifdef PROBE_P0
    if (IN(0)) { const int nrep = A.ph_hi > 100 ? 1 : 2; for (int rep = 0; rep < nrep; ++rep) { p0_prologue(A, lds, vcu, G, tid, wave, lane); __syncthreads(); if (rep + 1 < nrep) xcd_barrier(bar); } }
#else
    if (IN(0)) { p0_prologue(A, lds, vcu, G, tid, wave, lane); __syncthreads(); }
#endif
    SEAM(0);
    if (IN(1)) { Gemm g{(const bf16_t*)(ws + WS_XN), (const bf16_t*)(ws + WS_WIN), MT, PW, DM}; StaticOrder S; S.init(MT, PW, G, bx, DM);
        EpiStoreBf16<0> E{(bf16_t*)(ws + WS_Z), PW};
        gemm_phase<EpiStoreBf16<0>, StaticOrder, true, true>(lds, g, S, E);
        { const int nfull = (MT / 256) * (PW / 256) - 2 * G;
          if (G == 256 && bx >= nfull) convert_two(A.in[I_WGLU], SWD, SWD, (bf16*)(ws + WS_WGLU), A.in[I_WOUT], DM, DM, (bf16*)(ws + WS_WOUT), lds, bx - nfull, G - nfull, wave, lane);
          else if (G != 256) convert_two(A.in[I_WGLU], SWD, SWD, (bf16*)(ws + WS_WGLU), A.in[I_WOUT], DM, DM, (bf16*)(ws + WS_WOUT), lds, bx, G, wave, lane); } }
    SEAM(1);
    if (IN(2)) {
#ifdef PROBE_P2
      const int nrep2 = A.ph_hi > 100 ? 1 : 2;
      for (int rep = 0; rep < nrep2; ++rep) {
        if (rep) xcd_barrier(bar);
#else
      {
#endif
#ifndef SKIP_AP
        for (int u = vcu; u < 512; u += G) { int t_ = threadIdx.x; asm volatile("" : "+v"(t_)); const int l_ = t_ & 63, w_ = __builtin_amdgcn_readfirstlane(t_ >> 6); attn_prompt_unit(A, lds, u >> 6, (u >> 4) & 3, u & 15, t_, w_, l_); }
#endif
#ifndef SKIP_SP
        for (int u = vcu; u < 512; u += G) { int t_ = threadIdx.x; asm volatile("" : "+v"(t_)); const int l_ = t_ & 63, w_ = __builtin_amdgcn_readfirstlane(t_ >> 6); ssm_prompt_unit(A, lds, u >> 6, u & 63, t_, w_, l_); }
#endif
#ifndef SKIP_AS
        for (int u = vcu; u < 512; u += G) { int t_ = threadIdx.x; asm volatile("" : "+v"(t_)); const int l_ = t_ & 63, w_ = __builtin_amdgcn_readfirstlane(t_ >> 6); attn_sample_unit(A, lds, u >> 2, u & 3, t_, w_, l_); }
#endif
#ifndef SKIP_SS
        { int t_ = threadIdx.x; asm volatile("" : "+v"(t_)); const int l_ = t_ & 63, w_ = __builtin_amdgcn_readfirstlane(t_ >> 6);
          if ((G * NWAVES) % 64 == 0) ssm_sample_wave(A, lds, vcu * NWAVES + w_, G * NWAVES, w_, l_); }
#endif
        __syncthreads();
      }
    }
    SEAM(2);
    if (IN(3)) { Gemm g{(const bf16_t*)(ws + WS_G), (const bf16_t*)(ws + WS_WGLU), MT, SWD, SWD}; StaticOrder S; S.init(MT, SWD, G, bx, SWD);
        EpiGlu E{(const bf16_t*)(ws + WS_G), (bf16_t*)(ws + WS_SO), A.in[I_BGLU]};
        gemm_phase<EpiGlu, StaticOrder, true, true>(lds, g, S, E); }
    SEAM(3);
    if (IN(4)) {
        const bf16* ATT = (const bf16*)(ws + WS_ATT); const bf16* SO = (const bf16*)(ws + WS_SO); bf16* MIX = (bf16*)(ws + WS_MIX);
        for (int m = vcu * NWAVES + wave; m < MT; m += G * NWAVES) {
#pragma unroll
            for (int part = 0; part < 2; ++part) {
                const bf16* src = (part ? SO : ATT) + (size_t)m * 1024; const float* gn = A.in[part ? I_SOG : I_AOG];
                v4u w[2]; float f[16]; float ss = 0.f;
#pragma unroll
                for (int j = 0; j < 2; ++j) { w[j] = *(const v4u*)(src + 512 * j + 8 * lane);
                    f[8 * j + 0] = bflo(w[j].x); f[8 * j + 1] = bfhi(w[j].x); f[8 * j + 2] = bflo(w[j].y); f[8 * j + 3] = bfhi(w[j].y);
                    f[8 * j + 4] = bflo(w[j].z); f[8 * j + 5] = bfhi(w[j].z); f[8 * j + 6] = bflo(w[j].w); f[8 * j + 7] = bfhi(w[j].w); }
#pragma unroll
                for (int i = 0; i < 16; ++i) ss += f[i] * f[i];
                const float r = rsqrtf(wave_sum(ss) * (1.f / 1024.f) + EPSN);
#pragma unroll
                for (int j = 0; j < 2; ++j) { const f32x4 g0 = *(const f32x4*)(gn + 512 * j + 8 * lane), g1 = *(const f32x4*)(gn + 512 * j + 8 * lane + 4);
                    v4u o; o.x = pk2(f[8 * j + 0] * r * g0.x, f[8 * j + 1] * r * g0.y); o.y = pk2(f[8 * j + 2] * r * g0.z, f[8 * j + 3] * r * g0.w);
                    o.z = pk2(f[8 * j + 4] * r * g1.x, f[8 * j + 5] * r * g1.y); o.w = pk2(f[8 * j + 6] * r * g1.z, f[8 * j + 7] * r * g1.w);
                    *(v4u*)(MIX + (size_t)m * 2048 + 1024 * part + 512 * j + 8 * lane) = o; }
            }
        }
    }
    SEAM(4);
    if (IN(5)) { Gemm g{(const bf16_t*)(ws + WS_MIX), (const bf16_t*)(ws + WS_WOUT), MT, DM, DM}; StaticOrder S; S.init(MT, DM, G, bx, DM);
        EpiHres E{A.in[I_XP], A.in[I_XS], A.out + O_Y, (bf16_t*)(ws + WS_HG), A.in[I_MNG], (float*)(ws + WS_CTL)};
        gemm_phase<EpiHres, StaticOrder, true, true>(lds, g, S, E);
        { const int nfull = (MT / 256) * (DM / 256) - 2 * G;
          if (G == 256 && bx >= nfull) convert_two(A.in[I_WUP], DM, FF, (bf16*)(ws + WS_WUP), A.in[I_WDN], FF, DM, (bf16*)(ws + WS_WDN), lds, bx - nfull, G - nfull, wave, lane);
          else if (G != 256) convert_two(A.in[I_WUP], DM, FF, (bf16*)(ws + WS_WUP), A.in[I_WDN], FF, DM, (bf16*)(ws + WS_WDN), lds, bx, G, wave, lane); } }
    SEAM(5);
    if (IN(6)) { Gemm g{(const bf16_t*)(ws + WS_HG), (const bf16_t*)(ws + WS_WUP), MT, FF, DM}; StaticOrder S; S.init(MT, FF, G, bx, DM);
        EpiStoreBf16<2> E{(bf16_t*)(ws + WS_ACT), FF};
        gemm_phase<EpiStoreBf16<2>, StaticOrder, true, true>(lds, g, S, E); }
    SEAM(6);
    if (IN(7)) { Gemm g{(const bf16_t*)(ws + WS_ACT), (const bf16_t*)(ws + WS_WDN), MT, DM, FF};
        { StaticOrder S; S.init(MP, DM, G, bx, FF); EpiDown E{A.out + O_Y, (const float*)(ws + WS_CTL)};
          gemm_phase<EpiDown, StaticOrder, true, true>(lds, g, S, E); }
        { SampleSplitOrder<8, 16, 128> S; S.init(G, bx); EpiPartial E{(float*)(ws + WS_PART), 512};
          gemm_phase<EpiPartial, SampleSplitOrder<8, 16, 128>, true, true>(lds, g, S, E); } }
    SEAM(7);
    if (IN(8)) {
        const float* P = (const float*)(ws + WS_PART); const float* rowss = (const float*)(ws + WS_CTL); float* Y = A.out + O_Y + (size_t)MP * DM;
        for (int idx = vcu * NTHR + tid; idx < 512 * 512; idx += G * NTHR) {
            const int row = idx >> 9, c4 = idx & 511;
            f32x4 s = f32x4{0.f, 0.f, 0.f, 0.f};
#pragma unroll
            for (int k = 0; k < 16; ++k) s += ((const f32x4*)(P + (size_t)k * (512 * 2048)))[idx];
            const float ssr = __hip_atomic_load(rowss + MP + row, __ATOMIC_RELAXED, __HIP_MEMORY_SCOPE_AGENT);
            const float r2 = 1.0f / (ssr * (1.0f / 2048.0f) + 1e-6f);
            f32x4* y = (f32x4*)(Y + (size_t)row * DM) + c4; *y = *y + s * r2;
        }
    }
#undef IN
#undef SEAM
}
template <int LO, int HI> __global__ void __launch_bounds__(NTHR, 2) fwd_t(Args A) { fwd_body<LO, HI>(A); }

extern "C" void kernel_launch(void* const* d_in, const int* in_sizes, int n_in, void* d_out, int out_size, void* d_ws, size_t ws_size, hipStream_t stream) {
    static int grid = 0;
    if (grid == 0) {
        if (n_in != 27 || out_size != (int)O_END || ws_size < WS_END) { fprintf(stderr, "kernel_launch: unexpected shapes: n_in %d out %d ws %zu (need %zu)\n", n_in, out_size, ws_size, (size_t)WS_END); grid = -1; return; }
        int dev = 0, cus = 0, per_cu = 0;
        if (hipGetDevice(&dev) != hipSuccess || hipDeviceGetAttribute(&cus, hipDeviceAttributeMultiprocessorCount, dev) != hipSuccess) { grid = -1; return; }
#if MK_PER_PHASE
        const void* fns[NPHASE] = {(const void*)fwd_t<0, 1>, (const void*)fwd_t<1, 2>, (const void*)fwd_t<2, 3>, (const void*)fwd_t<3, 4>, (const void*)fwd_t<4, 5>, (const void*)fwd_t<5, 6>, (const void*)fwd_t<6, 7>, (const void*)fwd_t<7, 8>, (const void*)fwd_t<8, 9>};
        for (int i = 0; i < NPHASE; ++i) if (hipFuncSetAttribute(fns[i], hipFuncAttributeMaxDynamicSharedMemorySize, LDS_BYTES) != hipSuccess) { fprintf(stderr, "kernel_launch: hipFuncSetAttribute failed\n"); grid = -1; return; }
#else
        if (hipFuncSetAttribute((const void*)fwd_t<0, NPHASE>, hipFuncAttributeMaxDynamicSharedMemorySize, LDS_BYTES) != hipSuccess) { fprintf(stderr, "kernel_launch: hipFuncSetAttribute failed\n"); grid = -1; return; }
        if (hipOccupancyMaxActiveBlocksPerMultiprocessor(&per_cu, (const void*)fwd_t<0, NPHASE>, NTHR, LDS_BYTES) != hipSuccess || per_cu < 1) { fprintf(stderr, "kernel_launch: occupancy query says %d\n", per_cu); per_cu = 1; }
#endif
        (void)hipGetLastError();
        grid = cus;
    }
    if (grid < 0) return;
    (void)hipMemsetAsync((char*)d_ws + WS_CTL, 0, CTL_ZERO_BYTES, stream);
    Args a{};
    for (int i = 0; i < 27; ++i) a.in[i] = (const float*)d_in[i];
    a.out = (float*)d_out; a.ws = (unsigned char*)d_ws;
#if MK_PER_PHASE
    hipLaunchKernelGGL((fwd_t<0, 1>), dim3(grid), dim3(NTHR), LDS_BYTES, stream, a);
#if defined(DUP_PHASE)
    if (DUP_PHASE == 0) hipLaunchKernelGGL((fwd_t<0, 1>), dim3(grid), dim3(NTHR), LDS_BYTES, stream, a);
#endif
    hipLaunchKernelGGL((fwd_t<1, 2>), dim3(grid), dim3(NTHR), LDS_BYTES, stream, a);
#if defined(DUP_PHASE)
    if (DUP_PHASE == 1) hipLaunchKernelGGL((fwd_t<1, 2>), dim3(grid), dim3(NTHR), LDS_BYTES, stream, a);
#endif
    hipLaunchKernelGGL((fwd_t<2, 3>), dim3(grid), dim3(NTHR), LDS_BYTES, stream, a);
#if defined(DUP_PHASE)
    if (DUP_PHASE == 2) hipLaunchKernelGGL((fwd_t<2, 3>), dim3(grid), dim3(NTHR), LDS_BYTES, stream, a);
#endif
    hipLaunchKernelGGL((fwd_t<3, 4>), dim3(grid), dim3(NTHR), LDS_BYTES, stream, a);
#if defined(DUP_PHASE)
    if (DUP_PHASE == 3) hipLaunchKernelGGL((fwd_t<3, 4>), dim3(grid), dim3(NTHR), LDS_BYTES, stream, a);
#endif
    hipLaunchKernelGGL((fwd_t<4, 5>), dim3(grid), dim3(NTHR), LDS_BYTES, stream, a);
#if defined(DUP_PHASE)
    if (DUP_PHASE == 4) hipLaunchKernelGGL((fwd_t<4, 5>), dim3(grid), dim3(NTHR), LDS_BYTES, stream, a);
#endif
    hipLaunchKernelGGL((fwd_t<5, 6>), dim3(grid), dim3(NTHR), LDS_BYTES, stream, a);
#if defined(DUP_PHASE)
    if (DUP_PHASE == 5) hipLaunchKernelGGL((fwd_t<5, 6>), dim3(grid), dim3(NTHR), LDS_BYTES, stream, a);
#endif
    hipLaunchKernelGGL((fwd_t<6, 7>), dim3(grid), dim3(NTHR), LDS_BYTES, stream, a);
#if defined(DUP_PHASE)
    if (DUP_PHASE == 6) hipLaunchKernelGGL((fwd_t<6, 7>), dim3(grid), dim3(NTHR), LDS_BYTES, stream, a);
#endif
    hipLaunchKernelGGL((fwd_t<7, 8>), dim3(grid), dim3(NTHR), LDS_BYTES, stream, a);
#if defined(DUP_PHASE)
    if (DUP_PHASE == 7) hipLaunchKernelGGL((fwd_t<7, 8>), dim3(grid), dim3(NTHR), LDS_BYTES, stream, a);
#endif
    hipLaunchKernelGGL((fwd_t<8, 9>), dim3(grid), dim3(NTHR), LDS_BYTES, stream, a);
#if defined(DUP_PHASE)
    if (DUP_PHASE == 8) hipLaunchKernelGGL((fwd_t<8, 9>), dim3(grid), dim3(NTHR), LDS_BYTES, stream, a);
#endif
#else
    a.ph_lo = 0; a.ph_hi = NPHASE;
    void* kargs[] = {&a};
    hipError_t e = hipLaunchCooperativeKernel((const void*)fwd_t<0, NPHASE>, dim3(grid), dim3(NTHR), kargs, LDS_BYTES, stream);
    if (e != hipSuccess) fprintf(stderr, "cooperative launch failed: %s (grid %d)\n", hipGetErrorString(e), grid);
#endif
}
```

Baseline: 1.667 ms.

## Fuse mixer RMSNorm into attention/GLU epilogues and out-proj GEMM via row-scale

Removes the separate phase-4 normalization pass (and its grid barrier) by having the attention and GLU epilogues write straight into the MIX buffer while accumulating per-row sum-of-squares atomically. The norm gains are folded into the W_out weight during bf16 conversion. The two different row scales for the attention and SSM halves are applied inside the out-projection GEMM: the first half of the K accumulation is rescaled mid-K by the ratio of the two norms, and the SSM norm is applied at the end. It also replaces the first-seam grid sync with an unconditional cooperative grid sync plus xcd barriers. The cost is extra atomics, a larger control region to zero, and a mid-loop rescale that depends on the K split lining up exactly with the 1024-column halves.

```diff
diff --git a/kernel.hip b/kernel.hip
--- a/kernel.hip
+++ b/kernel.hip
@@ -18,7 +18,7 @@
 __host__ __device__ __forceinline__ void stage_rc(int b, int& R, int& C) { const int st = b / 1024, sb = b % 1024, swz = sb ^ (((sb >> 9) & 1) << 5); R = (st >> 1) * 16 + swz / 64; C = (st & 1) * 32 + (swz % 64) / 2; }
 __host__ __device__ __forceinline__ int perm32(int rho) { const int n = rho >> 4, i = rho & 15; return 8 * (i >> 2) + 4 * n + (i & 3); }
 
-struct Unit { int pm, pn, k0, nt; };
+struct Unit { int pm, pn, k0, nt, cont; };
 struct Gemm { const bf16_t* A; const bf16_t* Bt; int M, N, K; };
 
 struct StaticOrder {
@@ -28,7 +28,7 @@
         const long L = (long)i * G + c; if (L >= nwg) return false;
         int wgid = (int)L; { const int q = nwg / NXCD, r = nwg % NXCD, xcd = wgid % NXCD, off = wgid / NXCD; wgid = (xcd < r ? xcd * (q + 1) : r * (q + 1) + (xcd - r) * q) + off; }
         const int nig = WGM * nN, gid = wgid / nig, fm = gid * WGM, gsz = (nM - fm) < WGM ? (nM - fm) : WGM;
-        u.pm = fm + ((wgid % nig) % gsz); u.pn = (wgid % nig) / gsz; u.k0 = 0; u.nt = ntk; return true;
+        u.pm = fm + ((wgid % nig) % gsz); u.pn = (wgid % nig) / gsz; u.k0 = 0; u.nt = ntk; u.cont = 0; return true;
     }
     __device__ __forceinline__ void a_ready(const Unit&) const {}
     __device__ __forceinline__ void done(const Unit&) const {}
@@ -39,7 +39,7 @@
 __device__ __forceinline__ float bf_lo(unsigned w) { return __uint_as_float(w << 16); }
 __device__ __forceinline__ float bf_hi(unsigned w) { return __uint_as_float(w & 0xffff0000u); }
 template <int ACT> struct EpiStoreBf16 {
-    static constexpr bool PERM = true, AFTER_DRAIN = false;
+    static constexpr bool PERM = true, AFTER_DRAIN = false, MIDK = false;
     bf16_t* O; int ldc;
     __device__ __forceinline__ void operator()(const f32x4 (&acc)[2][2][4][2], const Unit& u, int wr, int wc, int fr, int fq) const {
         const int row0 = u.pm * BM + wr * 64 + fr; const int col0 = u.pn * BM + wc * 32 + 8 * fq;
@@ -57,29 +57,55 @@
     }
 };
 struct EpiGlu {
-    static constexpr bool PERM = true, AFTER_DRAIN = false;
-    const bf16_t* Gm; bf16_t* O; const float* bias;
+    static constexpr bool PERM = true, AFTER_DRAIN = false, MIDK = false;
+    const bf16_t* Gm; bf16_t* O; const float* bias; float* rowss;
     __device__ __forceinline__ void operator()(const f32x4 (&acc)[2][2][4][2], const Unit& u, int wr, int wc, int fr, int fq) const {
         const int row0 = u.pm * BM + wr * 64 + fr; const int col0 = u.pn * BM + wc * 32 + 8 * fq;
+        float ssq[8];
+#pragma unroll
+        for (int i = 0; i < 8; ++i) ssq[i] = 0.f;
 #pragma unroll
         for (int bj = 0; bj < 2; ++bj) { const f32x4 b0 = *(const f32x4*)(bias + col0 + bj * HALF), b1 = *(const f32x4*)(bias + col0 + bj * HALF + 4);
 #pragma unroll
             for (int ai = 0; ai < 2; ++ai)
 #pragma unroll
-                for (int m = 0; m < 4; ++m) { const size_t off = (size_t)(row0 + ai * HALF + m * 16) * 1024 + col0 + bj * HALF;
-                    const u32x4 gw = *(const u32x4*)(Gm + off);
+                for (int m = 0; m < 4; ++m) { const size_t row = (size_t)(row0 + ai * HALF + m * 16); const int col = col0 + bj * HALF;
+                    const u32x4 gw = *(const u32x4*)(Gm + row * 1024 + col);
                     const f32x4 a0 = acc[ai][bj][m][0] + b0, a1 = acc[ai][bj][m][1] + b1;
                     float g[8] = {bf_lo(gw.x), bf_hi(gw.x), bf_lo(gw.y), bf_hi(gw.y), bf_lo(gw.z), bf_hi(gw.z), bf_lo(gw.w), bf_hi(gw.w)};
-                    float o[8];
+                    float o[8]; float sq = 0.f;
 #pragma unroll
                     for (int i = 0; i < 4; ++i) { o[i] = g[i] / (1.f + __expf(-a0[i])); o[4 + i] = g[4 + i] / (1.f + __expf(-a1[i])); }
+#pragma unroll
+                    for (int i = 0; i < 8; ++i) sq += o[i] * o[i];
+                    ssq[ai * 4 + m] += sq;
                     u32x4 w; w.x = cvt_pk_bf16(o[0], o[1]); w.y = cvt_pk_bf16(o[2], o[3]); w.z = cvt_pk_bf16(o[4], o[5]); w.w = cvt_pk_bf16(o[6], o[7]);
-                    *(u32x4*)(O + off) = w; } }
+                    *(u32x4*)(O + row * 2048 + 1024 + col) = w; } }
+#pragma unroll
+        for (int ai = 0; ai < 2; ++ai)
+#pragma unroll
+            for (int m = 0; m < 4; ++m) { float v = ssq[ai * 4 + m]; v += __shfl_xor(v, 16); v += __shfl_xor(v, 32);
+                if (fq == 0) unsafeAtomicAdd(rowss + row0 + ai * HALF + m * 16, v); }
     }
 };
 struct EpiHres {
-    static constexpr bool PERM = false, AFTER_DRAIN = false;
-    const float* xp; const float* xs; float* Y; bf16_t* HG; const float* gm; float* rowss;
+    static constexpr bool PERM = false, AFTER_DRAIN = false, MIDK = true;
+    const float* xp; const float* xs; float* Y; bf16_t* HG; const float* gm; float* rowss; const float* ssa; const float* sss;
+    __device__ __forceinline__ float rnorm(const float* p, int row) const { return rsqrtf(__hip_atomic_load(p + row, __ATOMIC_RELAXED, __HIP_MEMORY_SCOPE_AGENT) * (1.0f / 1024.0f) + 1e-6f); }
+    __device__ __forceinline__ void midk(f32x4 (&acc)[2][2][4][2], const Unit& u, int wr, int fr) const {
+        int br = u.pm * BM + wr * 64 + fr; asm volatile("" : "+v"(br) :: "memory");
+        const float* pa = ssa + br; const float* ps = sss + br;
+#pragma unroll
+        for (int ai = 0; ai < 2; ++ai)
+#pragma unroll
+            for (int m = 0; m < 4; ++m) { const int o = ai * HALF + m * 16;
+                const float va = __hip_atomic_load(pa + o, __ATOMIC_RELAXED, __HIP_MEMORY_SCOPE_AGENT), vs = __hip_atomic_load(ps + o, __ATOMIC_RELAXED, __HIP_MEMORY_SCOPE_AGENT);
+                const float ratio = rsqrtf(va * (1.0f / 1024.0f) + 1e-6f) * sqrtf(vs * (1.0f / 1024.0f) + 1e-6f);
+#pragma unroll
+                for (int bj = 0; bj < 2; ++bj)
+#pragma unroll
+                    for (int n = 0; n < 2; ++n) acc[ai][bj][m][n] *= ratio; }
+    }
     __device__ __forceinline__ void operator()(const f32x4 (&acc)[2][2][4][2], const Unit& u, int wr, int wc, int fr, int fq) const {
         typedef unsigned u32x2v __attribute__((ext_vector_type(2)));
         const int colb = u.pn * BM + wc * 32 + 4 * fq;
@@ -88,23 +114,25 @@
 #pragma unroll
             for (int m = 0; m < 4; ++m) { const int row = u.pm * BM + ai * HALF + wr * 64 + m * 16 + fr;
                 const float* xrow = row < 16384 ? xp + (size_t)row * 2048 : xs + (size_t)(row - 16384) * 2048;
+                const float rs = rnorm(sss, row);
                 float ss = 0.f;
 #pragma unroll
                 for (int bj = 0; bj < 2; ++bj)
 #pragma unroll
                     for (int n = 0; n < 2; ++n) { const int col = colb + bj * HALF + n * 16;
                         const f32x4 xv = *(const f32x4*)(xrow + col); const f32x4 gv = *(const f32x4*)(gm + col);
-                        const f32x4 h = xv + acc[ai][bj][m][n];
+                        const f32x4 h = xv + acc[ai][bj][m][n] * rs;
                         *(f32x4*)(Y + (size_t)row * 2048 + col) = h;
                         ss += (h[0] * h[0] + h[1] * h[1]) + (h[2] * h[2] + h[3] * h[3]);
                         u32x2v w; w.x = cvt_pk_bf16(h[0] * gv[0], h[1] * gv[1]); w.y = cvt_pk_bf16(h[2] * gv[2], h[3] * gv[3]);
                         *(u32x2v*)(HG + (size_t)row * 2048 + col) = w; }
                 ss += __shfl_xor(ss, 16); ss += __shfl_xor(ss, 32);
-                if (fq == 0) unsafeAtomicAdd(rowss + row, ss); }
+                if (fq == 0) unsafeAtomicAdd(rowss + row, ss);
+                asm volatile("" ::: "memory"); }
     }
 };
 struct EpiDown {
-    static constexpr bool PERM = false, AFTER_DRAIN = false;
+    static constexpr bool PERM = false, AFTER_DRAIN = false, MIDK = false;
     float* Y; const float* rowss;
     __device__ __forceinline__ void operator()(const f32x4 (&acc)[2][2][4][2], const Unit& u, int wr, int wc, int fr, int fq) const {
         const int colb = u.pn * BM + wc * 32 + 4 * fq;
@@ -121,7 +149,7 @@
     }
 };
 struct EpiPartial {
-    static constexpr bool PERM = false, AFTER_DRAIN = false;
+    static constexpr bool PERM = false, AFTER_DRAIN = false, MIDK = false;
     float* P; int kper;
     __device__ __forceinline__ void operator()(const f32x4 (&acc)[2][2][4][2], const Unit& u, int wr, int wc, int fr, int fq) const {
         const int colb = u.pn * BM + wc * 32 + 4 * fq; float* base = P + (size_t)(u.k0 / kper) * (512 * 2048);
@@ -140,7 +168,18 @@
     __device__ __forceinline__ void init(int G_, int c_) { G = G_; c = c_; }
     __device__ __forceinline__ bool next(int i, Unit& u) const {
         const int item = i * G + c; if (item >= 2 * NN * NS) return false;
-        const int t = item / NS, s = item % NS; u.pm = 64 + t / NN; u.pn = t % NN; u.nt = NTK / NS; u.k0 = s * (NTK / NS) * BK; return true;
+        const int t = item / NS, s = item % NS; u.pm = 64 + t / NN; u.pn = t % NN; u.nt = NTK / NS; u.k0 = s * (NTK / NS) * BK; u.cont = 0; return true;
+    }
+    __device__ __forceinline__ void a_ready(const Unit&) const {}
+    __device__ __forceinline__ void done(const Unit&) const {}
+};
+
+struct HalfKOrder {
+    StaticOrder base;
+    __device__ __forceinline__ void init(int M, int N, int G_, int c_, int K) { base.init(M, N, G_, c_, K); }
+    __device__ __forceinline__ bool next(int i, Unit& u) const {
+        if (!base.next(i >> 1, u)) return false;
+        u.nt = base.ntk >> 1; u.k0 = (i & 1) * u.nt * BK; u.cont = (i & 1) ^ 1; return true;
     }
     __device__ __forceinline__ void a_ready(const Unit&) const {}
     __device__ __forceinline__ void done(const Unit&) const {}
@@ -204,6 +243,7 @@
         const bool has_next = S.next(ui + 1, nxt);
         const char* nA = has_next ? (const char*)g.A + (size_t)nxt.pm * tstep + (size_t)nxt.k0 * 2 : cA; const char* nB = has_next ? (const char*)g.Bt + (size_t)nxt.pn * tstep + (size_t)nxt.k0 * 2 : cB;
         for (int t = 0; t < nt; t += 2) {
+            if constexpr (Epi::MIDK) { if (t == (nt >> 1)) E.midk(acc, cur, wr, fr); }
             const bool last = (t == nt - 2);
             const char* a1 = cA + (size_t)(t + 1) * kstep;
             const char* a2 = last ? nA : cA + (size_t)(t + 2) * kstep; const char* b2 = last ? nB : cB + (size_t)(t + 2) * kstep;
@@ -289,7 +329,7 @@
 constexpr int LDS_BYTES = LDS_PHASE + 64;
 
 constexpr size_t MiB = 1u << 20;
-constexpr size_t WS_CTL = 0, CTL_ZERO_BYTES = 128 * 1024, WS_BAR = 96 * 1024;
+constexpr size_t WS_CTL = 0, CTL_ZERO_BYTES = 272 * 1024, WS_BAR = 96 * 1024, WS_SSA = 128 * 1024, WS_SSS = 200 * 1024;
 constexpr size_t WS_WIN = 1 * MiB, WS_WGLU = 11 * MiB, WS_WOUT = 13 * MiB, WS_WUP = 21 * MiB, WS_WDN = 53 * MiB;
 constexpr size_t WS_WSF = 85 * MiB, WS_WHF = 89 * MiB, WS_TF = 93 * MiB, WS_LAM = 94 * MiB + 512 * 1024, WS_LAM16 = WS_LAM + 32768, WS_BBAR = WS_LAM + 65536;
 constexpr size_t WS_HG = 96 * MiB;
@@ -316,13 +356,14 @@
 __device__ __forceinline__ int crow(int r, int hi) { return (r & 3) + 8 * (r >> 2) + 4 * hi; }
 __device__ __forceinline__ float gelu_tanh(float y) { const float z = 1.5957691216057308f * (y + 0.044715f * y * y * y); return y / (1.f + __expf(-z)); }
 
-__device__ __forceinline__ void p0_transpose_item(const float* W, int K, int N, bf16* WT, LAS float* scr, int item, int lane) {
+__device__ __forceinline__ void p0_transpose_item(const float* W, int K, int N, bf16* WT, LAS float* scr, int item, int lane, const float* g0 = nullptr, const float* g1 = nullptr) {
     const int nblk = N / 32, kb = item / nblk, nb = item % nblk, k0 = 64 * kb, n0 = 32 * nb;
     f32x4 v[8];
 #pragma unroll
     for (int i = 0; i < 8; ++i) v[i] = *(const f32x4*)(W + (size_t)(k0 + 8 * i + (lane >> 3)) * N + n0 + 4 * (lane & 7));
 #pragma unroll
-    for (int i = 0; i < 8; ++i) { LAS float* d = scr + (8 * i + (lane >> 3)) * 33 + 4 * (lane & 7); d[0] = v[i].x; d[1] = v[i].y; d[2] = v[i].z; d[3] = v[i].w; }
+    for (int i = 0; i < 8; ++i) { LAS float* d = scr + (8 * i + (lane >> 3)) * 33 + 4 * (lane & 7); float gs = 1.f; if (g0) { const int k = k0 + 8 * i + (lane >> 3); gs = k < (K >> 1) ? g0[k] : g1[k - (K >> 1)]; }
+        d[0] = v[i].x * gs; d[1] = v[i].y * gs; d[2] = v[i].z * gs; d[3] = v[i].w * gs; }
     asm volatile("s_waitcnt lgkmcnt(0)" ::: "memory");
     const int c = lane & 7;
 #pragma unroll
@@ -558,17 +599,21 @@
         qf[d0] = __builtin_bit_cast(bf16x8, w); }
 }
 __device__ __forceinline__ void load_qfrags(const bf16* zrow, int h, const float* gq, bf16x8 (&qf)[4], int hi) { v4u qw[4]; load_q_raw(zrow, h, hi, qw); finish_qfrags(qw, gq, qf, hi); }
-__device__ __forceinline__ void store_attn_out(bf16* orow  , const f32x16 (&o)[2], float inv, int hi) {
+__device__ __forceinline__ void store_attn_out(bf16* orow  , float* ssrow  , bool active, const f32x16 (&o)[2], float inv, int hi) {
+    float ss = 0.f;
 #pragma unroll
     for (int dt = 0; dt < 2; ++dt)
 #pragma unroll
-        for (int r4 = 0; r4 < 4; ++r4) { v2u w; w.x = pk2(o[dt][4 * r4] * inv, o[dt][4 * r4 + 1] * inv); w.y = pk2(o[dt][4 * r4 + 2] * inv, o[dt][4 * r4 + 3] * inv);
-            *(v2u*)(orow + 32 * dt + 8 * r4 + 4 * hi) = w; }
-}
-
+        for (int r4 = 0; r4 < 4; ++r4) { const float a = o[dt][4 * r4] * inv, b = o[dt][4 * r4 + 1] * inv, c = o[dt][4 * r4 + 2] * inv, d = o[dt][4 * r4 + 3] * inv;
+            ss += (a * a + b * b) + (c * c + d * d);
+            v2u w; w.x = pk2(a, b); w.y = pk2(c, d);
+            if (active) *(v2u*)(orow + 32 * dt + 8 * r4 + 4 * hi) = w; }
+    ss += __shfl_xor(ss, 32);
+    if (active && hi == 0) unsafeAtomicAdd(ssrow, ss);
+}
 __device__ __forceinline__ void attn_prompt_unit(const Args& A, LAS unsigned char* lds, int b, int kvh, int qb, int tid, int wave, int lane) {
     LAS bf16* Kl = (LAS bf16*)(lds + LDS_K); LAS bf16* Vt = (LAS bf16*)(lds + LDS_VT);
-    const bf16* Z = (const bf16*)(A.ws + WS_Z); bf16* ATT = (bf16*)(A.ws + WS_ATT);
+    const bf16* Z = (const bf16*)(A.ws + WS_Z); bf16* ATT = (bf16*)(A.ws + WS_MIX); float* SSA = (float*)(A.ws + WS_SSA);
     const int r32 = lane & 31, hi = lane >> 5;
     const int h = kvh * 4 + (wave >> 1);
     const int tok0 = b * 2048 + qb * 128 + 64 * (wave & 1) + r32;
@@ -593,13 +638,13 @@
         f32x16 o[2]; float inv;
         if (qb == 0) attn_qtile(Kl, Vt, jq, qf, 32 * jq + r32, slope2, sink2, 128, o, inv, r32, hi);
         else attn_qtile_fast(Kl, Vt, jq, qf, 32 * jq + r32, slope2, sink2, o, inv, r32, hi);
-        store_attn_out(ATT + (size_t)tok * AW + h * 64, o, inv, hi);
+        store_attn_out(ATT + (size_t)tok * DM + h * 64, SSA + tok, true, o, inv, hi);
     }
     __syncthreads();
 }
 __device__ __forceinline__ void attn_sample_unit(const Args& A, LAS unsigned char* lds, int n, int kvh, int tid, int wave, int lane) {
     LAS bf16* Kl = (LAS bf16*)(lds + LDS_K); LAS bf16* Vt = (LAS bf16*)(lds + LDS_VT);
-    const bf16* Z = (const bf16*)(A.ws + WS_Z); bf16* ATT = (bf16*)(A.ws + WS_ATT);
+    const bf16* Z = (const bf16*)(A.ws + WS_Z); bf16* ATT = (bf16*)(A.ws + WS_MIX); float* SSA = (float*)(A.ws + WS_SSA);
     const int r32 = lane & 31, hi = lane >> 5;
     {
         const int row = tid >> 2, qt = tid & 3; const size_t src = ((size_t)(n * 128 + row) * 4 + kvh) * 64 + 16 * qt;
@@ -628,7 +673,7 @@
         bf16x8 qf[4]; load_qfrags(Z + (size_t)tok * PW, h, A.in[I_QG], qf, hi);
         f32x16 o[2]; float inv;
         attn_qtile_fast(Kl, Vt, 0, qf, t, slope2, sink2, o, inv, r32, hi);
-        if (r32 < 16) store_attn_out(ATT + (size_t)tok * AW + h * 64, o, inv, hi);
+        store_attn_out(ATT + (size_t)tok * DM + h * 64, SSA + tok, r32 < 16, o, inv, hi);
     }
     __syncthreads();
 }
@@ -753,11 +798,11 @@
     }
 }
 
-__device__ __forceinline__ void convert_two(const float* W1, int K1, int N1, bf16* T1, const float* W2, int K2, int N2, bf16* T2, LAS unsigned char* lds, int w, int nw, int wave, int lane) {
+__device__ __forceinline__ void convert_two(const float* W1, int K1, int N1, bf16* T1, const float* W2, int K2, int N2, bf16* T2, LAS unsigned char* lds, int w, int nw, int wave, int lane, const float* g0 = nullptr, const float* g1 = nullptr) {
     LAS float* scr = (LAS float*)(lds + wave * 8448);
     const int i1 = (K1 / 64) * (N1 / 32), i2 = (K2 / 64) * (N2 / 32);
     for (int it = w * NWAVES + wave; it < i1 + i2; it += nw * NWAVES) {
-        if (it < i1) p0_transpose_item(W1, K1, N1, T1, scr, it, lane); else p0_transpose_item(W2, K2, N2, T2, scr, it - i1, lane);
+        if (it < i1) p0_transpose_item(W1, K1, N1, T1, scr, it, lane); else p0_transpose_item(W2, K2, N2, T2, scr, it - i1, lane, g0, g1);
     }
 }
 #define XB_TMO      128
@@ -840,7 +885,8 @@
     __syncthreads();
     XcdBarrier bar; bar.bar = (unsigned*)(ws + WS_BAR); bar.x = 0; bar.st = bst;
     if (HI - LO > 1) bar = xcd_barrier_post((unsigned*)(ws + WS_BAR), bst);
-#define SEAM(k) do { if (IN(k) && IN((k) + 1)) { if ((k) == 0) cg::this_grid().sync(); else xcd_barrier(bar); } } while (0)
+#define SEAM(k) do { if (IN(k) && IN((k) + 1)) { xcd_barrier(bar); } } while (0)
+    if (HI - LO > 1) cg::this_grid().sync();
     using namespace pg8;
 #ifdef PROBE_P0
     if (IN(0)) { const int nrep = A.ph_hi > 100 ? 1 : 2; for (int rep = 0; rep < nrep; ++rep) { p0_prologue(A, lds, vcu, G, tid, wave, lane); __syncthreads(); if (rep + 1 < nrep) xcd_barrier(bar); } }
@@ -852,8 +898,8 @@
         EpiStoreBf16<0> E{(bf16_t*)(ws + WS_Z), PW};
         gemm_phase<EpiStoreBf16<0>, StaticOrder, true, true>(lds, g, S, E);
         { const int nfull = (MT / 256) * (PW / 256) - 2 * G;
-          if (G == 256 && bx >= nfull) convert_two(A.in[I_WGLU], SWD, SWD, (bf16*)(ws + WS_WGLU), A.in[I_WOUT], DM, DM, (bf16*)(ws + WS_WOUT), lds, bx - nfull, G - nfull, wave, lane);
-          else if (G != 256) convert_two(A.in[I_WGLU], SWD, SWD, (bf16*)(ws + WS_WGLU), A.in[I_WOUT], DM, DM, (bf16*)(ws + WS_WOUT), lds, bx, G, wave, lane); } }
+          if (G == 256 && bx >= nfull) convert_two(A.in[I_WGLU], SWD, SWD, (bf16*)(ws + WS_WGLU), A.in[I_WOUT], DM, DM, (bf16*)(ws + WS_WOUT), lds, bx - nfull, G - nfull, wave, lane, A.in[I_AOG], A.in[I_SOG]);
+          else if (G != 256) convert_two(A.in[I_WGLU], SWD, SWD, (bf16*)(ws + WS_WGLU), A.in[I_WOUT], DM, DM, (bf16*)(ws + WS_WOUT), lds, bx, G, wave, lane, A.in[I_AOG], A.in[I_SOG]); } }
     SEAM(1);
     if (IN(2)) {
 #ifdef PROBE_P2
@@ -866,49 +912,43 @@
 #ifndef SKIP_AP
         for (int u = vcu; u < 512; u += G) { int t_ = threadIdx.x; asm volatile("" : "+v"(t_)); const int l_ = t_ & 63, w_ = __builtin_amdgcn_readfirstlane(t_ >> 6); attn_prompt_unit(A, lds, u >> 6, (u >> 4) & 3, u & 15, t_, w_, l_); }
 #endif
+#ifdef DUP_AP
+        __syncthreads();
+        for (int u = vcu; u < 512; u += G) { int t_ = threadIdx.x; asm volatile("" : "+v"(t_)); const int l_ = t_ & 63, w_ = __builtin_amdgcn_readfirstlane(t_ >> 6); attn_prompt_unit(A, lds, u >> 6, (u >> 4) & 3, u & 15, t_, w_, l_); }
+#endif
 #ifndef SKIP_SP
         for (int u = vcu; u < 512; u += G) { int t_ = threadIdx.x; asm volatile("" : "+v"(t_)); const int l_ = t_ & 63, w_ = __builtin_amdgcn_readfirstlane(t_ >> 6); ssm_prompt_unit(A, lds, u >> 6, u & 63, t_, w_, l_); }
 #endif
+#ifdef DUP_SP
+        __syncthreads();
+        for (int u = vcu; u < 512; u += G) { int t_ = threadIdx.x; asm volatile("" : "+v"(t_)); const int l_ = t_ & 63, w_ = __builtin_amdgcn_readfirstlane(t_ >> 6); ssm_prompt_unit(A, lds, u >> 6, u & 63, t_, w_, l_); }
+#endif
 #ifndef SKIP_AS
+        for (int u = vcu; u < 512; u += G) { int t_ = threadIdx.x; asm volatile("" : "+v"(t_)); const int l_ = t_ & 63, w_ = __builtin_amdgcn_readfirstlane(t_ >> 6); attn_sample_unit(A, lds, u >> 2, u & 3, t_, w_, l_); }
+#endif
+#ifdef DUP_AS
+        __syncthreads();
         for (int u = vcu; u < 512; u += G) { int t_ = threadIdx.x; asm volatile("" : "+v"(t_)); const int l_ = t_ & 63, w_ = __builtin_amdgcn_readfirstlane(t_ >> 6); attn_sample_unit(A, lds, u >> 2, u & 3, t_, w_, l_); }
 #endif
 #ifndef SKIP_SS
         { int t_ = threadIdx.x; asm volatile("" : "+v"(t_)); const int l_ = t_ & 63, w_ = __builtin_amdgcn_readfirstlane(t_ >> 6);
           if ((G * NWAVES) % 64 == 0) ssm_sample_wave(A, lds, vcu * NWAVES + w_, G * NWAVES, w_, l_); }
 #endif
+#ifdef DUP_SS
+        __syncthreads();
+        { int t_ = threadIdx.x; asm volatile("" : "+v"(t_)); const int l_ = t_ & 63, w_ = __builtin_amdgcn_readfirstlane(t_ >> 6);
+          if ((G * NWAVES) % 64 == 0) ssm_sample_wave(A, lds, vcu * NWAVES + w_, G * NWAVES, w_, l_); }
+#endif
         __syncthreads();
       }
     }
     SEAM(2);
     if (IN(3)) { Gemm g{(const bf16_t*)(ws + WS_G), (const bf16_t*)(ws + WS_WGLU), MT, SWD, SWD}; StaticOrder S; S.init(MT, SWD, G, bx, SWD);
-        EpiGlu E{(const bf16_t*)(ws + WS_G), (bf16_t*)(ws + WS_SO), A.in[I_BGLU]};
+        EpiGlu E{(const bf16_t*)(ws + WS_G), (bf16_t*)(ws + WS_MIX), A.in[I_BGLU], (float*)(ws + WS_SSS)};
         gemm_phase<EpiGlu, StaticOrder, true, true>(lds, g, S, E); }
     SEAM(3);
-    if (IN(4)) {
-        const bf16* ATT = (const bf16*)(ws + WS_ATT); const bf16* SO = (const bf16*)(ws + WS_SO); bf16* MIX = (bf16*)(ws + WS_MIX);
-        for (int m = vcu * NWAVES + wave; m < MT; m += G * NWAVES) {
-#pragma unroll
-            for (int part = 0; part < 2; ++part) {
-                const bf16* src = (part ? SO : ATT) + (size_t)m * 1024; const float* gn = A.in[part ? I_SOG : I_AOG];
-                v4u w[2]; float f[16]; float ss = 0.f;
-#pragma unroll
-                for (int j = 0; j < 2; ++j) { w[j] = *(const v4u*)(src + 512 * j + 8 * lane);
-                    f[8 * j + 0] = bflo(w[j].x); f[8 * j + 1] = bfhi(w[j].x); f[8 * j + 2] = bflo(w[j].y); f[8 * j + 3] = bfhi(w[j].y);
-                    f[8 * j + 4] = bflo(w[j].z); f[8 * j + 5] = bfhi(w[j].z); f[8 * j + 6] = bflo(w[j].w); f[8 * j + 7] = bfhi(w[j].w); }
-#pragma unroll
-                for (int i = 0; i < 16; ++i) ss += f[i] * f[i];
-                const float r = rsqrtf(wave_sum(ss) * (1.f / 1024.f) + EPSN);
-#pragma unroll
-                for (int j = 0; j < 2; ++j) { const f32x4 g0 = *(const f32x4*)(gn + 512 * j + 8 * lane), g1 = *(const f32x4*)(gn + 512 * j + 8 * lane + 4);
-                    v4u o; o.x = pk2(f[8 * j + 0] * r * g0.x, f[8 * j + 1] * r * g0.y); o.y = pk2(f[8 * j + 2] * r * g0.z, f[8 * j + 3] * r * g0.w);
-                    o.z = pk2(f[8 * j + 4] * r * g1.x, f[8 * j + 5] * r * g1.y); o.w = pk2(f[8 * j + 6] * r * g1.z, f[8 * j + 7] * r * g1.w);
-                    *(v4u*)(MIX + (size_t)m * 2048 + 1024 * part + 512 * j + 8 * lane) = o; }
-            }
-        }
-    }
-    SEAM(4);
     if (IN(5)) { Gemm g{(const bf16_t*)(ws + WS_MIX), (const bf16_t*)(ws + WS_WOUT), MT, DM, DM}; StaticOrder S; S.init(MT, DM, G, bx, DM);
-        EpiHres E{A.in[I_XP], A.in[I_XS], A.out + O_Y, (bf16_t*)(ws + WS_HG), A.in[I_MNG], (float*)(ws + WS_CTL)};
+        EpiHres E{A.in[I_XP], A.in[I_XS], A.out + O_Y, (bf16_t*)(ws + WS_HG), A.in[I_MNG], (float*)(ws + WS_CTL), (const float*)(ws + WS_SSA), (const float*)(ws + WS_SSS)};
         gemm_phase<EpiHres, StaticOrder, true, true>(lds, g, S, E);
         { const int nfull = (MT / 256) * (DM / 256) - 2 * G;
           if (G == 256 && bx >= nfull) convert_two(A.in[I_WUP], DM, FF, (bf16*)(ws + WS_WUP), A.in[I_WDN], FF, DM, (bf16*)(ws + WS_WDN), lds, bx - nfull, G - nfull, wave, lane);
```

Result: no change. 1.647 ms (-1.2%).
